# Performance work log

Measured on AMD Instinct MI355X. Metric: run time of the kernel, lower is better.

The kernel has to match this reference:

```python
"""Hybrid decoder trunk with parallel, gated token mixers (Griffin-style merge).

Each of the DEPTH layers computes
  h = RMSNorm(x)
  one combined input projection h @ w_in whose columns are partitioned among
    A: chunked gMLP spatial gating (4 channel groups, 128x128 causal position-mixing matrix per group)
    B: sliding-window GQA (window 128, 8 q heads / 2 kv heads, per-head attention sinks, partial rotary)
    C: gated DeltaNet (4 heads, short causal conv on q/k/v, per-head decay, WY-chunked delta rule)
    and the three per-channel sigmoid gate pre-activations (one D_MODEL-wide gate per branch)
  each branch -> D_MODEL via its own projection, merged = sum_i sigmoid(gate_i) * branch_i
  x = x + merged @ w_out
  x = x + SwiGLU(RMSNorm(x))
followed by one final RMSNorm.

Inputs: x (BATCH, SEQ, D_MODEL) float32, positions (BATCH, SEQ) int32, per-layer parameters
stacked on a leading DEPTH axis. Output: (BATCH, SEQ, D_MODEL).
"""
import jax
import jax.numpy as jnp
from jax import lax
import numpy as np

D_MODEL = 1024
BATCH = 2
SEQ = 8192
DEPTH = 2

MIX_WIDTH = D_MODEL // 2
N_BRANCH = 3
NORM_EPS = 1e-6

SGU_GROUPS = 4
SGU_CHUNK = 128
SGU_WIDTH = MIX_WIDTH
SGU_GROUP_DIM = SGU_WIDTH // SGU_GROUPS

SWA_HEADS = 8
SWA_KV_HEADS = 2
SWA_HEAD_DIM = MIX_WIDTH // SWA_HEADS
SWA_GROUP = SWA_HEADS // SWA_KV_HEADS
WINDOW = 128
ROPE_THETA = 500000.0
ROPE_DIM = SWA_HEAD_DIM // 4

DN_HEADS = 4
DN_HEAD_DIM = MIX_WIDTH // DN_HEADS
DN_CONV = 4
DN_CHUNK = 64

D_FF = ((8 * D_MODEL // 3 + 255) // 256) * 256

IN_WIDTHS = (SGU_WIDTH, SGU_WIDTH,
             SWA_HEADS * SWA_HEAD_DIM, SWA_KV_HEADS * SWA_HEAD_DIM, SWA_KV_HEADS * SWA_HEAD_DIM,
             3 * MIX_WIDTH, MIX_WIDTH, DN_HEADS, DN_HEADS,
             N_BRANCH * D_MODEL)
IN_COLS = sum(IN_WIDTHS)


def rmsnorm(x, g):
    xf = x.astype(jnp.float32)
    y = xf * lax.rsqrt(jnp.mean(xf * xf, axis=-1, keepdims=True) + NORM_EPS)
    return (y * g.astype(jnp.float32)).astype(x.dtype)


def layernorm(x, g, b):
    xf = x.astype(jnp.float32)
    xc = xf - jnp.mean(xf, axis=-1, keepdims=True)
    y = xc * lax.rsqrt(jnp.mean(xc * xc, axis=-1, keepdims=True) + NORM_EPS)
    return (y * g.astype(jnp.float32) + b.astype(jnp.float32)).astype(x.dtype)


def l2norm(x):
    return x * lax.rsqrt(jnp.sum(x * x, axis=-1, keepdims=True) + NORM_EPS)


def split_columns(t):
    parts, start = [], 0
    for w in IN_WIDTHS:
        parts.append(t[..., start:start + w])
        start += w
    return parts


def rotary_tables(positions):
    inv_freq = ROPE_THETA ** (-jnp.arange(0, ROPE_DIM, 2, dtype=jnp.float32) / ROPE_DIM)
    ang = positions.astype(jnp.float32)[..., None] * inv_freq
    return jnp.cos(ang)[:, :, None, :], jnp.sin(ang)[:, :, None, :]


def apply_partial_rope(x, cos, sin):
    half = ROPE_DIM // 2
    x1, x2, rest = x[..., :half], x[..., half:ROPE_DIM], x[..., ROPE_DIM:]
    c, s = cos.astype(x.dtype), sin.astype(x.dtype)
    return jnp.concatenate([x1 * c - x2 * s, x2 * c + x1 * s, rest], axis=-1)


def spatial_gating(u, v, ln_g, ln_b, w_s, b_s):
    B_, S_ = u.shape[:2]
    nc = S_ // SGU_CHUNK
    vn = layernorm(v, ln_g, ln_b).reshape(B_, nc, SGU_CHUNK, SGU_GROUPS, SGU_GROUP_DIM)
    causal = jnp.tril(jnp.ones((SGU_CHUNK, SGU_CHUNK), dtype=bool))
    w_causal = jnp.where(causal, w_s, 0.0).astype(vn.dtype)
    mixed = jnp.einsum('gts,bnsgc->bntgc', w_causal, vn) + b_s.T.astype(vn.dtype)[None, None, :, :, None]
    return u * mixed.reshape(B_, S_, SGU_WIDTH)


def sliding_window_attention(q, k, v, sinks, cos, sin):
    B_, S_ = q.shape[:2]
    nc = S_ // WINDOW
    q = apply_partial_rope(q, cos, sin) * (SWA_HEAD_DIM ** -0.5)
    k = apply_partial_rope(k, cos, sin)
    qb = q.reshape(B_, nc, WINDOW, SWA_KV_HEADS, SWA_GROUP, SWA_HEAD_DIM)

    def band(t):
        cur = t.reshape(B_, nc, WINDOW, SWA_KV_HEADS, SWA_HEAD_DIM)
        prev = jnp.concatenate([jnp.zeros_like(cur[:, :1]), cur[:, :-1]], axis=1)
        return jnp.concatenate([prev, cur], axis=2)

    kb, vb = band(k), band(v)
    logits = jnp.einsum('bnqkgd,bnskd->bnkgqs', qb, kb).astype(jnp.float32)
    qi = jnp.arange(WINDOW)[:, None]
    sj = jnp.arange(2 * WINDOW)[None, :]
    diff = qi + WINDOW - sj
    in_band = (diff >= 0) & (diff < WINDOW)
    valid = (jnp.arange(nc) > 0)[:, None, None] | (sj >= WINDOW)[None]
    mask = in_band[None] & valid
    logits = jnp.where(mask[None, :, None, None], logits, -jnp.inf)
    sink = jnp.broadcast_to(sinks.astype(jnp.float32).reshape(1, 1, SWA_KV_HEADS, SWA_GROUP, 1, 1),
                            logits.shape[:-1] + (1,))
    probs = jax.nn.softmax(jnp.concatenate([logits, sink], axis=-1), axis=-1)[..., :-1]
    out = jnp.einsum('bnkgqs,bnskd->bnqkgd', probs.astype(vb.dtype), vb)
    return out.reshape(B_, S_, SWA_HEADS * SWA_HEAD_DIM)


def causal_short_conv(x, w):
    S_ = x.shape[1]
    xp = jnp.pad(x, ((0, 0), (DN_CONV - 1, 0), (0, 0)))
    out = xp[:, 0:S_] * w[0]
    for i in range(1, DN_CONV):
        out = out + xp[:, i:i + S_] * w[i]
    return jax.nn.silu(out)


def gated_deltanet(qkv, z, beta_logit, a_logit, conv_w, a_log, dt_bias, norm_g):
    B_, S_ = qkv.shape[:2]
    in_dtype = qkv.dtype
    nt = S_ // DN_CHUNK
    H, hd, C = DN_HEADS, DN_HEAD_DIM, DN_CHUNK
    qkv = causal_short_conv(qkv, conv_w).astype(jnp.float32)
    q = l2norm(qkv[..., :MIX_WIDTH].reshape(B_, S_, H, hd)) * (hd ** -0.5)
    k = l2norm(qkv[..., MIX_WIDTH:2 * MIX_WIDTH].reshape(B_, S_, H, hd))
    v = qkv[..., 2 * MIX_WIDTH:].reshape(B_, S_, H, hd)
    beta = jax.nn.sigmoid(beta_logit.astype(jnp.float32))
    g = -jnp.exp(a_log.astype(jnp.float32)) * jax.nn.softplus(a_logit.astype(jnp.float32) + dt_bias.astype(jnp.float32))

    def to_chunks(t):
        t = t.reshape((B_, nt, C) + t.shape[2:])
        return jnp.swapaxes(jnp.swapaxes(t, 0, 1), 2, 3)

    q, k, v, beta, g = to_chunks(q), to_chunks(k), to_chunks(v), to_chunks(beta), to_chunks(g)
    gc = jnp.cumsum(g, axis=-1)
    tril = jnp.tril(jnp.ones((C, C), dtype=bool))
    strict = jnp.tril(jnp.ones((C, C), dtype=bool), -1)
    decay = jnp.exp(jnp.where(tril, gc[..., :, None] - gc[..., None, :], -jnp.inf))
    k_beta = k * beta[..., None]
    lower = jnp.where(strict, jnp.einsum('nbhid,nbhjd->nbhij', k_beta, k) * decay, 0.0)
    a_mat = lower + jnp.eye(C, dtype=jnp.float32)
    rhs = jnp.concatenate([v * beta[..., None], k_beta * jnp.exp(gc)[..., None]], axis=-1)
    sol = lax.linalg.triangular_solve(a_mat, rhs, left_side=True, lower=True, unit_diagonal=True)
    u_c, w_c = sol[..., :hd], sol[..., hd:]
    attn = jnp.einsum('nbhid,nbhjd->nbhij', q, k) * decay
    q_dec = q * jnp.exp(gc)[..., None]
    k_dec = k * jnp.exp(gc[..., -1:] - gc)[..., None]
    c_dec = jnp.exp(gc[..., -1])

    def step(state, xs):
        qd, wc, uc, at, kd, cd = xs
        v_new = uc - jnp.einsum('bhcd,bhde->bhce', wc, state)
        o_c = jnp.einsum('bhcd,bhde->bhce', qd, state) + jnp.einsum('bhij,bhje->bhie', at, v_new)
        state = state * cd[..., None, None] + jnp.einsum('bhcd,bhce->bhde', kd, v_new)
        return state, o_c

    state0 = jnp.zeros((B_, H, hd, hd), dtype=jnp.float32)
    _, o = lax.scan(step, state0, (q_dec, w_c, u_c, attn, k_dec, c_dec))
    o = jnp.swapaxes(jnp.swapaxes(o, 0, 1), 2, 3).reshape(B_, S_, H, hd)
    o = rmsnorm(o, norm_g) * jax.nn.silu(z.astype(jnp.float32).reshape(B_, S_, H, hd))
    return o.reshape(B_, S_, MIX_WIDTH).astype(in_dtype)


def setup_inputs(seed: int = 0) -> dict:
    key = jax.random.key(seed)
    ks = jax.random.split(key, 20)
    f32 = jnp.float32

    def nrm(k, shape, scale):
        return jax.random.normal(k, shape, dtype=f32) * scale

    dt = jnp.exp(jax.random.uniform(ks[11], (DEPTH, DN_HEADS), dtype=f32,
                                    minval=np.log(1e-3), maxval=np.log(1e-1)))
    return {
        'x': nrm(ks[0], (BATCH, SEQ, D_MODEL), 1.0),
        'positions': jnp.broadcast_to(jnp.arange(SEQ, dtype=jnp.int32), (BATCH, SEQ)),
        'attn_norm': 1.0 + nrm(ks[1], (DEPTH, D_MODEL), 0.02),
        'w_in': nrm(ks[2], (DEPTH, D_MODEL, IN_COLS), D_MODEL ** -0.5),
        'sgu_ln_g': 1.0 + nrm(ks[3], (DEPTH, SGU_WIDTH), 0.02),
        'sgu_ln_b': nrm(ks[4], (DEPTH, SGU_WIDTH), 0.02),
        'sgu_w': nrm(ks[5], (DEPTH, SGU_GROUPS, SGU_CHUNK, SGU_CHUNK), SGU_CHUNK ** -0.5),
        'sgu_b': 1.0 + nrm(ks[6], (DEPTH, SGU_GROUPS, SGU_CHUNK), 0.02),
        'attn_sinks': nrm(ks[7], (DEPTH, SWA_HEADS), 0.5),
        'dn_conv_w': nrm(ks[8], (DEPTH, DN_CONV, 3 * MIX_WIDTH), DN_CONV ** -0.5),
        'dn_a_log': jnp.log(jax.random.uniform(ks[9], (DEPTH, DN_HEADS), dtype=f32, minval=1.0, maxval=16.0)),
        'dn_dt_bias': dt + jnp.log(-jnp.expm1(-dt)),
        'dn_norm': 1.0 + nrm(ks[10], (DEPTH, DN_HEAD_DIM), 0.02),
        'w_branch': nrm(ks[12], (DEPTH, N_BRANCH, MIX_WIDTH, D_MODEL), MIX_WIDTH ** -0.5),
        'w_out': nrm(ks[13], (DEPTH, D_MODEL, D_MODEL), D_MODEL ** -0.5),
        'ffn_norm': 1.0 + nrm(ks[14], (DEPTH, D_MODEL), 0.02),
        'w_gate_up': nrm(ks[15], (DEPTH, D_MODEL, 2 * D_FF), D_MODEL ** -0.5),
        'w_down': nrm(ks[16], (DEPTH, D_FF, D_MODEL), D_FF ** -0.5),
        'final_norm': 1.0 + nrm(ks[17], (D_MODEL,), 0.02),
    }


def reference(x, positions, attn_norm, w_in, sgu_ln_g, sgu_ln_b, sgu_w, sgu_b, attn_sinks,
              dn_conv_w, dn_a_log, dn_dt_bias, dn_norm, w_branch, w_out, ffn_norm,
              w_gate_up, w_down, final_norm):
    B_, S_ = x.shape[:2]
    cos, sin = rotary_tables(positions)
    for layer in range(DEPTH):
        h = rmsnorm(x, attn_norm[layer])
        proj = jnp.einsum('bsd,dc->bsc', h, w_in[layer])
        u_a, v_a, q_b, k_b, v_b, qkv_c, z_c, beta_c, a_c, gate_pre = split_columns(proj)
        out_a = spatial_gating(jax.nn.gelu(u_a), jax.nn.gelu(v_a), sgu_ln_g[layer], sgu_ln_b[layer],
                               sgu_w[layer], sgu_b[layer])
        out_b = sliding_window_attention(q_b.reshape(B_, S_, SWA_HEADS, SWA_HEAD_DIM),
                                         k_b.reshape(B_, S_, SWA_KV_HEADS, SWA_HEAD_DIM),
                                         v_b.reshape(B_, S_, SWA_KV_HEADS, SWA_HEAD_DIM),
                                         attn_sinks[layer], cos, sin)
        out_c = gated_deltanet(qkv_c, z_c, beta_c, a_c, dn_conv_w[layer], dn_a_log[layer],
                               dn_dt_bias[layer], dn_norm[layer])
        branches = jnp.stack([out_a, out_b, out_c], axis=0)
        branch_d = jnp.einsum('nbsc,ncd->nbsd', branches, w_branch[layer])
        gates = jax.nn.sigmoid(gate_pre.reshape(B_, S_, N_BRANCH, D_MODEL))
        merged = jnp.einsum('bsnd,nbsd->bsd', gates, branch_d)
        x = x + jnp.einsum('bsd,de->bse', merged, w_out[layer])
        h2 = rmsnorm(x, ffn_norm[layer])
        gu = jnp.einsum('bsd,df->bsf', h2, w_gate_up[layer])
        x = x + jnp.einsum('bsf,fd->bsd', jax.nn.silu(gu[..., :D_FF]) * gu[..., D_FF:], w_down[layer])
    return rmsnorm(x, final_norm)
```

## Files before the change

### kernel.hip

```cpp
#include <hip/hip_runtime.h>
#include <hip/hip_cooperative_groups.h>
#include <cstdio>
#include <cstdint>
namespace cg = cooperative_groups;
namespace pg8 {
#define PG8_LAS __attribute__((address_space(3)))
typedef unsigned short bf16_t;
typedef short bf16x8 __attribute__((ext_vector_type(8)));
typedef float f32x4 __attribute__((ext_vector_type(4)));
typedef unsigned u32x4 __attribute__((ext_vector_type(4)));
constexpr int BM = 256, BK = 64, HALF = 128, HTB = HALF * BK * 2  , STAGE_BYTES = 8 * HTB, NXCD = 8, WGM = 8;

__host__ __device__ __forceinline__ int lds_byte(int r, int c) { const int st = (r >> 4) * 2 + (c >> 5), rr = r & 15, cc = c & 31, ob = rr * 64 + cc * 2; return st * 1024 + (ob ^ (((ob >> 9) & 1) << 5)); }
__host__ __device__ __forceinline__ void stage_rc(int b, int& R, int& C) { const int st = b / 1024, sb = b % 1024, swz = sb ^ (((sb >> 9) & 1) << 5); R = (st >> 1) * 16 + swz / 64; C = (st & 1) * 32 + (swz % 64) / 2; }
__host__ __device__ __forceinline__ int perm32(int rho) { const int n = rho >> 4, i = rho & 15; return 8 * (i >> 2) + 4 * n + (i & 3); }

struct Unit { int pm, pn, idx; };
struct Gemm { const bf16_t* A; const bf16_t* Bt; int M, N, K; };

struct StaticOrder {
    int nM, nN, nwg, G, c;
    __host__ __device__ void init(int M, int N, int G_, int c_) { nM = M / BM; nN = N / BM; nwg = nM * nN; G = G_; c = c_; }
    __host__ __device__ bool next(int i, Unit& u) const {
        const long L = (long)i * G + c; if (L >= nwg) return false;
        int wgid = (int)L; { const int q = nwg / NXCD, r = nwg % NXCD, xcd = wgid % NXCD, off = wgid / NXCD; wgid = (xcd < r ? xcd * (q + 1) : r * (q + 1) + (xcd - r) * q) + off; }
        const int nig = WGM * nN, gid = wgid / nig, fm = gid * WGM, gsz = (nM - fm) < WGM ? (nM - fm) : WGM;
        u.pm = fm + ((wgid % nig) % gsz); u.pn = (wgid % nig) / gsz; u.idx = i; return true;
    }
    __device__ __forceinline__ void a_ready(const Unit&) const {}
    __device__ __forceinline__ void done(const Unit&) const {}
};

typedef float f32x2 __attribute__((ext_vector_type(2)));
typedef __bf16 bf16v2 __attribute__((ext_vector_type(2)));
typedef unsigned u32x2 __attribute__((ext_vector_type(2)));
__device__ __forceinline__ unsigned pk2(float lo, float hi) { f32x2 v = {lo, hi}; bf16v2 r = __builtin_convertvector(v, bf16v2); return __builtin_bit_cast(unsigned, r); }
__device__ __forceinline__ float bflo(unsigned w) { return __uint_as_float(w << 16); }
__device__ __forceinline__ float bfhi(unsigned w) { return __uint_as_float(w & 0xffff0000u); }
__device__ __forceinline__ float fast_sigmoid(float x) { return __builtin_amdgcn_rcpf(1.0f + __expf(-x)); }
__device__ __forceinline__ float gelu_tanh(float x) { const float u = 1.5957691216f * (x + 0.044715f * x * x * x); return x * fast_sigmoid(u); }
constexpr float NORM_EPS = 1e-6f;
__device__ __forceinline__ float row_rstd(const float* rowsq, int row) {
    const f32x4* p = (const f32x4*)(rowsq + (size_t)row * 16); const f32x4 a = p[0], b = p[1], c = p[2], d = p[3];
    const float s = ((a.x + a.y) + (a.z + a.w)) + ((b.x + b.y) + (b.z + b.w)) + ((c.x + c.y) + (c.z + c.w)) + ((d.x + d.y) + (d.z + d.w));
    return __builtin_amdgcn_rsqf(s * (1.0f / 1024.0f) + NORM_EPS);
}
constexpr int LRS_OFF = STAGE_BYTES, LRS_MAX_UNITS = 8;
template <class Sched> __device__ __forceinline__ void prep_rstd(PG8_LAS unsigned char* lds, const Sched& S, const float* rowsq) {
    PG8_LAS float* t = (PG8_LAS float*)(lds + LRS_OFF); Unit u;
#pragma unroll 1
    for (int i = 0; i < LRS_MAX_UNITS; ++i) { if (!S.next(i, u)) break; if (threadIdx.x < 256) t[i * 256 + threadIdx.x] = row_rstd(rowsq, u.pm * BM + threadIdx.x); asm volatile("" ::: "memory"); }
    __syncthreads();
}
struct EpiProj {
    static constexpr bool PERM = true, AFTER_DRAIN = false;
    bf16_t *uv, *qkvb, *qkvc, *z; const PG8_LAS float* lrs; float* ba;
    __device__ __forceinline__ void operator()(const f32x4 (&acc)[2][2][4][2], const Unit& u, int wr, int wc, int fr, int fq) const {
        const int pn = u.pn; bf16_t* base; int ldc, colt; bool act = false;
        if (pn == 15) {
            if (wc == 0 && fq == 0) {
#pragma unroll
                for (int ai = 0; ai < 2; ++ai)
#pragma unroll
                    for (int m = 0; m < 4; ++m) { const int rl = wr * 64 + fr + ai * HALF + m * 16; const float rs = lrs[u.idx * 256 + rl]; float* bp = ba + (size_t)(u.pm * BM + rl) * 8;
                        *(f32x4*)bp = acc[ai][0][m][0] * rs; *(f32x4*)(bp + 4) = acc[ai][0][m][1] * rs; } }
            return; }
        if (pn < 4) { base = uv; ldc = 1024; colt = pn * 256; act = true; }
        else if (pn < 7) { base = qkvb; ldc = 768; colt = (pn - 4) * 256; }
        else if (pn < 13) { base = qkvc; ldc = 1536; colt = (pn - 7) * 256; }
        else { base = z; ldc = 512; colt = (pn - 13) * 256; }
        const int row0 = u.pm * BM + wr * 64 + fr, col0 = colt + wc * 32 + 8 * fq;
#pragma unroll
        for (int ai = 0; ai < 2; ++ai)
#pragma unroll
            for (int m = 0; m < 4; ++m) { const int row = row0 + ai * HALF + m * 16; const float rs = lrs[u.idx * 256 + (row - u.pm * BM)]; bf16_t* rowp = base + (size_t)row * ldc + col0;
#pragma unroll
                for (int bj = 0; bj < 2; ++bj) { f32x4 v0 = acc[ai][bj][m][0] * rs, v1 = acc[ai][bj][m][1] * rs;
                    if (act) {
#pragma unroll
                        for (int j = 0; j < 4; ++j) { v0[j] = gelu_tanh(v0[j]); v1[j] = gelu_tanh(v1[j]); } }
                    u32x4 w; w.x = pk2(v0[0], v0[1]); w.y = pk2(v0[2], v0[3]); w.z = pk2(v1[0], v1[1]); w.w = pk2(v1[2], v1[3]);
                    *(u32x4*)(rowp + bj * HALF) = w; } }
    }
};
struct EpiSig {
    static constexpr bool PERM = true, AFTER_DRAIN = false;
    bf16_t* sig; const PG8_LAS float* lrs;
    __device__ __forceinline__ void operator()(const f32x4 (&acc)[2][2][4][2], const Unit& u, int wr, int wc, int fr, int fq) const {
        const int row0 = u.pm * BM + wr * 64 + fr, col0 = u.pn * BM + wc * 32 + 8 * fq;
#pragma unroll
        for (int ai = 0; ai < 2; ++ai)
#pragma unroll
            for (int m = 0; m < 4; ++m) { const int row = row0 + ai * HALF + m * 16; const float rs = lrs[u.idx * 256 + (row - u.pm * BM)]; bf16_t* rowp = sig + (size_t)row * 1024 + col0;
#pragma unroll
                for (int bj = 0; bj < 2; ++bj) { f32x4 v0 = acc[ai][bj][m][0] * rs, v1 = acc[ai][bj][m][1] * rs;
#pragma unroll
                    for (int j = 0; j < 4; ++j) { v0[j] = fast_sigmoid(v0[j]); v1[j] = fast_sigmoid(v1[j]); }
                    u32x4 w; w.x = pk2(v0[0], v0[1]); w.y = pk2(v0[2], v0[3]); w.z = pk2(v1[0], v1[1]); w.w = pk2(v1[2], v1[3]);
                    *(u32x4*)(rowp + bj * HALF) = w; } }
    }
};
template <bool ACCUM> struct EpiMerge {
    static constexpr bool PERM = true, AFTER_DRAIN = false;
    const bf16_t* sig; bf16_t* mg;
    __device__ __forceinline__ void operator()(const f32x4 (&acc)[2][2][4][2], const Unit& u, int wr, int wc, int fr, int fq) const {
        const int row0 = u.pm * BM + wr * 64 + fr, col0 = u.pn * BM + wc * 32 + 8 * fq;
#pragma unroll
        for (int ai = 0; ai < 2; ++ai)
#pragma unroll
            for (int m = 0; m < 4; ++m) { const size_t off = (size_t)(row0 + ai * HALF + m * 16) * 1024 + col0;
#pragma unroll
                for (int bj = 0; bj < 2; ++bj) { const u32x4 s = *(const u32x4*)(sig + off + bj * HALF);
                    f32x4 v0 = acc[ai][bj][m][0], v1 = acc[ai][bj][m][1];
                    v0[0] *= bflo(s.x); v0[1] *= bfhi(s.x); v0[2] *= bflo(s.y); v0[3] *= bfhi(s.y); v1[0] *= bflo(s.z); v1[1] *= bfhi(s.z); v1[2] *= bflo(s.w); v1[3] *= bfhi(s.w);
                    if (ACCUM) { const u32x4 o = *(const u32x4*)(mg + off + bj * HALF);
                        v0[0] += bflo(o.x); v0[1] += bfhi(o.x); v0[2] += bflo(o.y); v0[3] += bfhi(o.y); v1[0] += bflo(o.z); v1[1] += bfhi(o.z); v1[2] += bflo(o.w); v1[3] += bfhi(o.w); }
                    u32x4 w; w.x = pk2(v0[0], v0[1]); w.y = pk2(v0[2], v0[3]); w.z = pk2(v1[0], v1[1]); w.w = pk2(v1[2], v1[3]); *(u32x4*)(mg + off + bj * HALF) = w; } }
    }
};
template <bool F32OUT> struct EpiResid {
    static constexpr bool PERM = true, AFTER_DRAIN = false;
    bf16_t* xb; float* rowsq; float* xout;
    __device__ __forceinline__ void operator()(const f32x4 (&acc)[2][2][4][2], const Unit& u, int wr, int wc, int fr, int fq) const {
        const int row0 = u.pm * BM + wr * 64 + fr, col0 = u.pn * BM + wc * 32 + 8 * fq;
#pragma unroll
        for (int ai = 0; ai < 2; ++ai)
#pragma unroll
            for (int m = 0; m < 4; ++m) { const int row = row0 + ai * HALF + m * 16; const size_t off = (size_t)row * 1024 + col0; float ss = 0.f;
#pragma unroll
                for (int bj = 0; bj < 2; ++bj) { const u32x4 xo = *(const u32x4*)(xb + off + bj * HALF);
                    f32x4 v0 = acc[ai][bj][m][0], v1 = acc[ai][bj][m][1];
                    v0[0] += bflo(xo.x); v0[1] += bfhi(xo.x); v0[2] += bflo(xo.y); v0[3] += bfhi(xo.y); v1[0] += bflo(xo.z); v1[1] += bfhi(xo.z); v1[2] += bflo(xo.w); v1[3] += bfhi(xo.w);
                    if (F32OUT) { *(f32x4*)(xout + off + bj * HALF) = v0; *(f32x4*)(xout + off + bj * HALF + 4) = v1; }
                    else { u32x4 w; w.x = pk2(v0[0], v0[1]); w.y = pk2(v0[2], v0[3]); w.z = pk2(v1[0], v1[1]); w.w = pk2(v1[2], v1[3]); *(u32x4*)(xb + off + bj * HALF) = w; }
                    ss += ((v0[0] * v0[0] + v0[1] * v0[1]) + (v0[2] * v0[2] + v0[3] * v0[3])) + ((v1[0] * v1[0] + v1[1] * v1[1]) + (v1[2] * v1[2] + v1[3] * v1[3])); }
                ss += __shfl_xor(ss, 16); ss += __shfl_xor(ss, 32);
                if (fq == 0) rowsq[(size_t)row * 16 + u.pn * 4 + wc] = ss; }
    }
};
struct EpiGU {
    static constexpr bool PERM = true, AFTER_DRAIN = false;
    bf16_t* hid; const PG8_LAS float* lrs;
    __device__ __forceinline__ void operator()(const f32x4 (&acc)[2][2][4][2], const Unit& u, int wr, int wc, int fr, int fq) const {
        const int row0 = u.pm * BM + wr * 64 + fr, col0 = u.pn * HALF + wc * 32 + 8 * fq;
#pragma unroll
        for (int ai = 0; ai < 2; ++ai)
#pragma unroll
            for (int m = 0; m < 4; ++m) { const int row = row0 + ai * HALF + m * 16; const float rs = lrs[u.idx * 256 + (row - u.pm * BM)];
                float o[8];
#pragma unroll
                for (int n = 0; n < 2; ++n)
#pragma unroll
                    for (int j = 0; j < 4; ++j) { const float g = acc[ai][0][m][n][j] * rs, up = acc[ai][1][m][n][j] * rs; o[n * 4 + j] = g * fast_sigmoid(g) * up; }
                u32x4 w; w.x = pk2(o[0], o[1]); w.y = pk2(o[2], o[3]); w.z = pk2(o[4], o[5]); w.w = pk2(o[6], o[7]);
                *(u32x4*)(hid + (size_t)row * 2816 + col0) = w; }
    }
};

template <class Epi, class Sched, bool ALIGN_EPI = false, bool SP2 = false>
__device__ __forceinline__ void gemm_phase(PG8_LAS unsigned char* lds, const Gemm g, const Sched& S, const Epi& E) {
    int tid_ = threadIdx.x; asm volatile("" : "+v"(tid_));
    const int tid = tid_, wid = __builtin_amdgcn_readfirstlane(tid >> 6), lane = tid & 63, wr = wid >> 2, wc = wid & 3, fr = lane & 15, fq = lane >> 4;
    const int K = g.K, nt = K / BK;
    unsigned voffA[2], voffB[2];
#pragma unroll
    for (int i = 0; i < 2; ++i) { int R, C; stage_rc(tid * 16 + i * 8192, R, C); const int Rb = Epi::PERM ? ((R & ~31) + perm32(R & 31)) : R;
        voffA[i] = (unsigned)(R * K + C) * 2u; voffB[i] = (unsigned)(Rb * K + C) * 2u; }
    const size_t kstep = (size_t)(BK * 2);
    const size_t hstep = (size_t)HALF * K * 2;
    const size_t tstep = 2 * hstep;
    const unsigned ldsw = (unsigned)wid * 1024u;
    const int aoff = lds_byte(wr * 64 + fr, fq * 8), boff = lds_byte(wc * 32 + fr, fq * 8);
#define PG8_SA(b, h) (((b) * 2 + (h)) * HTB)
#define PG8_SB(b, h) ((4 + (b) * 2 + (h)) * HTB)
#define PG8_STAGE(bufoff, gbase, voff) do { _Pragma("unroll") for (int _i = 0; _i < 2; ++_i) \
        __builtin_amdgcn_global_load_lds((const unsigned*)((const char*)(gbase) + (voff)[_i]), (PG8_LAS unsigned*)(lds + (bufoff) + ldsw + _i * 8192), 16, 0, 0); } while (0)
#define PG8_LDA(dst, b, h) do { _Pragma("unroll") for (int m = 0; m < 4; ++m) _Pragma("unroll") for (int k = 0; k < 2; ++k) dst[m][k] = *(const PG8_LAS bf16x8*)(lds + PG8_SA(b, h) + aoff + m * 2048 + k * 1024); } while (0)
#define PG8_LDB(dst, b, h) do { _Pragma("unroll") for (int n = 0; n < 2; ++n) _Pragma("unroll") for (int k = 0; k < 2; ++k) dst[n][k] = *(const PG8_LAS bf16x8*)(lds + PG8_SB(b, h) + boff + n * 2048 + k * 1024); } while (0)
#define PG8_MMA(ai, bj, At, Bt) do { __builtin_amdgcn_s_setprio(1); _Pragma("unroll") for (int m = 0; m < 4; ++m) _Pragma("unroll") for (int n = 0; n < 2; ++n) _Pragma("unroll") for (int k = 0; k < 2; ++k) \
        acc[ai][bj][m][n] = __builtin_amdgcn_mfma_f32_16x16x32_bf16(Bt[n][k], At[m][k], acc[ai][bj][m][n], 0, 0, 0); __builtin_amdgcn_s_setprio(0); } while (0)
#define PG8_WAIT_V(n) asm volatile("s_waitcnt vmcnt(" #n ")" ::: "memory")
#define PG8_WAIT_L(n) asm volatile("s_waitcnt lgkmcnt(" #n ")" ::: "memory")
#define PG8_BAR __builtin_amdgcn_s_barrier()
#define PG8_SCHED __builtin_amdgcn_sched_barrier(0)
    Unit cur, nxt; int ui = 0;
    if (!S.next(0, cur)) return;
    f32x4 acc[2][2][4][2];
#pragma unroll
    for (int a = 0; a < 2; ++a)
#pragma unroll
        for (int b = 0; b < 2; ++b)
#pragma unroll
            for (int m = 0; m < 4; ++m)
#pragma unroll
                for (int n = 0; n < 2; ++n) acc[a][b][m][n] = (f32x4){0.f, 0.f, 0.f, 0.f};
    bf16x8 At[4][2], B0[2][2], B1[2][2];
    const char* cA = (const char*)g.A + (size_t)cur.pm * tstep; const char* cB = (const char*)g.Bt + (size_t)cur.pn * tstep;
    S.a_ready(cur);
    if constexpr (SP2) {
        PG8_STAGE(PG8_SB(0, 0), cB, voffB); PG8_STAGE(PG8_SB(0, 1), cB + hstep, voffB); PG8_STAGE(PG8_SA(0, 0), cA, voffA); PG8_STAGE(PG8_SA(0, 1), cA + hstep, voffA);
        if (wr == 1) PG8_BAR;
        PG8_WAIT_V(2); PG8_BAR;
        PG8_STAGE(PG8_SB(1, 0), cB + kstep, voffB); PG8_STAGE(PG8_SA(1, 0), cA + kstep, voffA); PG8_STAGE(PG8_SB(1, 1), cB + hstep + kstep, voffB);
        PG8_WAIT_V(6); PG8_BAR;
    } else {
        PG8_STAGE(PG8_SB(0, 0), cB, voffB); PG8_STAGE(PG8_SA(0, 0), cA, voffA); PG8_STAGE(PG8_SB(0, 1), cB + hstep, voffB); PG8_STAGE(PG8_SA(0, 1), cA + hstep, voffA);
        if (wr == 1) PG8_BAR;
        PG8_WAIT_V(4); PG8_BAR;
        PG8_STAGE(PG8_SB(1, 0), cB + kstep, voffB); PG8_STAGE(PG8_SA(1, 0), cA + kstep, voffA); PG8_STAGE(PG8_SB(1, 1), cB + hstep + kstep, voffB);
        PG8_WAIT_V(6); PG8_BAR;
    }
    for (;;) {
        const bool has_next = S.next(ui + 1, nxt);
        const char* nA = has_next ? (const char*)g.A + (size_t)nxt.pm * tstep : cA; const char* nB = has_next ? (const char*)g.Bt + (size_t)nxt.pn * tstep : cB;
        for (int t = 0; t < nt; t += 2) {
            const bool last = (t == nt - 2);
            const char* a1 = cA + (size_t)(t + 1) * kstep;
            const char* a2 = last ? nA : cA + (size_t)(t + 2) * kstep; const char* b2 = last ? nB : cB + (size_t)(t + 2) * kstep;
            const char* a3 = a2 + kstep; const char* b3 = b2 + kstep;
            if (last && has_next) S.a_ready(nxt);
            if constexpr (SP2) {
            PG8_LDB(B0, 0, 0); PG8_LDB(B1, 0, 1); PG8_SCHED; PG8_LDA(At, 0, 0); PG8_STAGE(PG8_SA(1, 1), a1 + hstep, voffA);
            PG8_WAIT_V(8); PG8_WAIT_L(0); PG8_BAR; PG8_MMA(0, 0, At, B0); PG8_MMA(0, 1, At, B1); PG8_BAR; PG8_SCHED;
            PG8_LDA(At, 0, 1); PG8_STAGE(PG8_SB(0, 0), b2, voffB); PG8_STAGE(PG8_SB(0, 1), b2 + hstep, voffB); PG8_STAGE(PG8_SA(0, 0), a2, voffA);
            PG8_WAIT_V(8); PG8_WAIT_L(0); PG8_BAR; PG8_MMA(1, 0, At, B0); PG8_MMA(1, 1, At, B1); PG8_BAR; PG8_SCHED;
            PG8_LDB(B0, 1, 0); PG8_LDB(B1, 1, 1); PG8_SCHED; PG8_LDA(At, 1, 0); PG8_STAGE(PG8_SA(0, 1), a2 + hstep, voffA);
            PG8_WAIT_V(8); PG8_WAIT_L(0); PG8_BAR; PG8_MMA(0, 0, At, B0); PG8_MMA(0, 1, At, B1); PG8_BAR; PG8_SCHED;
            PG8_LDA(At, 1, 1); PG8_STAGE(PG8_SB(1, 0), b3, voffB); PG8_STAGE(PG8_SB(1, 1), b3 + hstep, voffB); PG8_STAGE(PG8_SA(1, 0), a3, voffA);
            PG8_WAIT_V(8); PG8_WAIT_L(0); PG8_BAR; PG8_MMA(1, 0, At, B0); PG8_MMA(1, 1, At, B1); PG8_BAR; PG8_SCHED;
            } else {
            PG8_LDB(B0, 0, 0); PG8_SCHED; PG8_LDA(At, 0, 0); PG8_STAGE(PG8_SA(1, 1), a1 + hstep, voffA);
            PG8_WAIT_L(8); PG8_BAR; PG8_WAIT_L(0); PG8_MMA(0, 0, At, B0); PG8_BAR; PG8_SCHED;
            PG8_LDB(B1, 0, 1); PG8_STAGE(PG8_SB(0, 0), b2, voffB);
            PG8_BAR; PG8_WAIT_L(0); PG8_MMA(0, 1, At, B1); PG8_BAR;
            PG8_LDA(At, 0, 1); PG8_STAGE(PG8_SA(0, 0), a2, voffA);
            PG8_BAR; PG8_WAIT_L(0); PG8_MMA(1, 0, At, B0); PG8_BAR; PG8_SCHED;
            PG8_STAGE(PG8_SB(0, 1), b2 + hstep, voffB);
            PG8_WAIT_V(6); PG8_BAR; PG8_MMA(1, 1, At, B1); PG8_BAR;
            PG8_LDB(B0, 1, 0); PG8_SCHED; PG8_LDA(At, 1, 0); PG8_STAGE(PG8_SA(0, 1), a2 + hstep, voffA);
            PG8_WAIT_L(8); PG8_BAR; PG8_WAIT_L(0); PG8_MMA(0, 0, At, B0); PG8_BAR; PG8_SCHED;
            PG8_LDB(B1, 1, 1); PG8_STAGE(PG8_SB(1, 0), b3, voffB);
            PG8_BAR; PG8_WAIT_L(0); PG8_MMA(0, 1, At, B1); PG8_BAR;
            PG8_LDA(At, 1, 1); PG8_STAGE(PG8_SA(1, 0), a3, voffA);
            PG8_BAR; PG8_WAIT_L(0); PG8_MMA(1, 0, At, B0); PG8_BAR; PG8_SCHED;
            PG8_STAGE(PG8_SB(1, 1), b3 + hstep, voffB);
            PG8_WAIT_V(6); PG8_BAR; PG8_MMA(1, 1, At, B1); PG8_BAR;
            }
        }
        if constexpr (ALIGN_EPI) { if (wr == 0) PG8_BAR; }
        if constexpr (!Epi::AFTER_DRAIN) { E(acc, cur, wr, wc, fr, fq); S.done(cur); }
        if (!has_next) break;
#pragma unroll
        for (int a = 0; a < 2; ++a)
#pragma unroll
            for (int b = 0; b < 2; ++b)
#pragma unroll
                for (int m = 0; m < 4; ++m)
#pragma unroll
                    for (int n = 0; n < 2; ++n) acc[a][b][m][n] = (f32x4){0.f, 0.f, 0.f, 0.f};
        cur = nxt; cA = nA; cB = nB; ++ui;
        if constexpr (ALIGN_EPI) { if (wr == 1) PG8_BAR; }
    }
    PG8_WAIT_V(0);
    if constexpr (!ALIGN_EPI) { if (wr == 0) PG8_BAR; }
    PG8_BAR;
    if constexpr (Epi::AFTER_DRAIN) { E.fused(acc, cur, wr, wc, fr, fq, lds, wid, lane); S.done(cur); }
#undef PG8_SA
#undef PG8_SB
#undef PG8_STAGE
#undef PG8_LDA
#undef PG8_LDB
#undef PG8_MMA
#undef PG8_WAIT_V
#undef PG8_WAIT_L
#undef PG8_BAR
#undef PG8_SCHED
}
}

#ifndef USE_CG_SYNC
#define USE_CG_SYNC 0
#endif
constexpr int NWAVES = 8, NTHR = 512;
constexpr int TT = 16384, SEQ = 8192, DM = 1024, DEPTH = 2, INC = 6920, DFF = 2816;
constexpr int C_QKVC = 1792, C_BETA = 3840, C_GATE = 3848;
constexpr int NMIX = 3840, NMIXP = 4096;
constexpr size_t MiB = 1u << 20, KiB = 1u << 10;
constexpr size_t WS_CTL = 0, CTL_ZERO_BYTES = 64 * KiB;
constexpr size_t WS_ROWSQ = 1 * MiB;
constexpr size_t WS_BA = 2 * MiB;
constexpr size_t WS_CD = 2 * MiB + 512 * KiB;
constexpr size_t WS_WBA = WS_CD + 64 * KiB;
constexpr size_t WS_SGUW = 2 * MiB + 768 * KiB;
constexpr size_t WS_WIN = 3 * MiB;
constexpr size_t WS_WG = WS_WIN + 4096 * 1024 * 2;
constexpr size_t WS_WBR = WS_WG + 3072 * 1024 * 2;
constexpr size_t WS_WOUT = WS_WBR + 3 * 1024 * 512 * 2;
constexpr size_t WS_XB = 22 * MiB;
constexpr size_t WS_UV = 54 * MiB;
constexpr size_t WS_QKVB = 86 * MiB;
constexpr size_t WS_WGU = WS_QKVB;
constexpr size_t WS_WDN = WS_QKVB + 5632 * 1024 * 2;
constexpr size_t WS_QKVC = 110 * MiB;
constexpr size_t WS_BR = WS_QKVC;
constexpr size_t WS_Z = 158 * MiB;
constexpr size_t WS_DN = 174 * MiB;
constexpr size_t WS_HID = 110 * MiB;
constexpr size_t WS_END = 246 * MiB;
static_assert(WS_WOUT + 1024 * 1024 * 2 <= WS_XB && WS_WDN + 1024 * 2816 * 2 <= WS_QKVC && WS_HID + (size_t)TT * DFF * 2 <= WS_END && WS_DN + 1024 * 72 * KiB <= WS_END, "ws map");
constexpr int DN_TASK_BYTES = 73728, DN_OFF_W = 0, DN_OFF_QD = 16384, DN_OFF_AT = 32768, DN_OFF_KD = 40960, DN_OFF_U = 57344;
constexpr int LDS_BYTES = 163840, MISC_OFF = LDS_BYTES - 256;

#define LAS __attribute__((address_space(3)))
typedef unsigned short bf16;
typedef float f32x4 __attribute__((ext_vector_type(4)));
typedef float f32x16 __attribute__((ext_vector_type(16)));
typedef short bf16x8 __attribute__((ext_vector_type(8)));
typedef unsigned u32x4 __attribute__((ext_vector_type(4)));
typedef unsigned u32x2 __attribute__((ext_vector_type(2)));
using pg8::pk2; using pg8::bflo; using pg8::bfhi; using pg8::fast_sigmoid; using pg8::NORM_EPS;
#define MFMA32(a, b, c) __builtin_amdgcn_mfma_f32_32x32x16_bf16((a), (b), (c), 0, 0, 0)
__device__ __forceinline__ int crow(int reg, int h) { return (reg & 3) + 8 * (reg >> 2) + 4 * h; }
__device__ __forceinline__ bf16x8 pack_step(const f32x16& x, int s) {
    u32x4 p; p.x = pk2(x[8 * s], x[8 * s + 1]); p.y = pk2(x[8 * s + 2], x[8 * s + 3]); p.z = pk2(x[8 * s + 4], x[8 * s + 5]); p.w = pk2(x[8 * s + 6], x[8 * s + 7]);
    return __builtin_bit_cast(bf16x8, p);
}
__device__ __forceinline__ float wave_sum(float v) {
#pragma unroll
    for (int o = 1; o < 64; o <<= 1) v += __shfl_xor(v, o);
    return v;
}
__device__ __forceinline__ f32x16 zero16() { f32x16 z; for (int i = 0; i < 16; ++i) z[i] = 0.f; return z; }

struct Params {
    const float* x; const int* pos; const float* attn_norm; const float* w_in; const float* sgu_ln_g; const float* sgu_ln_b; const float* sgu_w; const float* sgu_b;
    const float* sinks; const float* conv_w; const float* a_log; const float* dt_bias; const float* dn_norm; const float* w_branch; const float* w_out; const float* ffn_norm;
    const float* w_gate_up; const float* w_down; const float* final_norm;
    float* out; unsigned char* ws; int ph_lo, ph_hi;
};
struct Frame { LAS unsigned char* lds; int tid, lane, wave, vb, G; };

constexpr int TR_SCR = 64 * 68 * 4;
template <int MAP> __device__ __forceinline__ void transpose_item(const float* W, int ldw, int ncol0, int K, int N, const float* kscale, bf16* WT, LAS float* scr, int item, int lane) {
    const int nblk = N / 64, kb = item / nblk, nb = item % nblk, k0 = 64 * kb, n0 = 64 * nb, r4 = lane >> 4, c4 = lane & 15;
    f32x4 v[16];
#pragma unroll
    for (int i = 0; i < 16; ++i) v[i] = *(const f32x4*)(W + (size_t)(k0 + 4 * i + r4) * ldw + ncol0 + n0 + 4 * c4);
    if (kscale) {
#pragma unroll
        for (int i = 0; i < 16; ++i) v[i] = v[i] * kscale[k0 + 4 * i + r4]; }
#pragma unroll
    for (int i = 0; i < 16; ++i) { const int r = 4 * i + r4; *(LAS f32x4*)(scr + r * 68 + ((4 * c4 + 4 * (r >> 3)) & 63)) = v[i]; }
    asm volatile("s_waitcnt lgkmcnt(0)" ::: "memory");
    const int kc = lane & 7, nn = lane >> 3;
#pragma unroll
    for (int j = 0; j < 8; ++j) { const int n = nn + 8 * j; const LAS float* sp = scr + (8 * kc) * 68 + ((n + 4 * kc) & 63);
        u32x4 o; o.x = pk2(sp[0 * 68], sp[1 * 68]); o.y = pk2(sp[2 * 68], sp[3 * 68]); o.z = pk2(sp[4 * 68], sp[5 * 68]); o.w = pk2(sp[6 * 68], sp[7 * 68]);
        const int gn = n0 + n; int dr = gn;
        if (MAP == 1) { const int f = gn < DFF ? gn : gn - DFF; dr = (f >> 7) * 256 + (gn < DFF ? 0 : 128) + (f & 127); }
        *(u32x4*)(WT + (size_t)dr * K + k0 + 8 * kc) = o; }
    asm volatile("s_waitcnt lgkmcnt(0)" ::: "memory");
}
__device__ __forceinline__ void p0_attn_weights(const Frame& F, const Params& P, int l) {
    LAS float* scr = (LAS float*)(F.lds + F.wave * TR_SCR);
    const int gw = F.vb * NWAVES + F.wave, NGW = F.G * NWAVES;
    const float* win = P.w_in + (size_t)l * DM * INC; const float* an = P.attn_norm + l * DM;
    constexpr int I_MIX = 16 * (NMIX / 64), I_G = 16 * (3072 / 64), I_BR = 8 * 16, I_O = 16 * 16, NIT = I_MIX + I_G + 3 * I_BR + I_O;
#pragma unroll 1
    for (int it = gw; it < NIT; it += NGW) {
        int r = it;
        if (r < I_MIX) { transpose_item<0>(win, INC, 0, DM, NMIX, an, (bf16*)(P.ws + WS_WIN), scr, r, F.lane); continue; } r -= I_MIX;
        if (r < I_G) { transpose_item<0>(win, INC, C_GATE, DM, 3072, an, (bf16*)(P.ws + WS_WG), scr, r, F.lane); continue; } r -= I_G;
        if (r < 3 * I_BR) { const int n = r / I_BR; transpose_item<0>(P.w_branch + ((size_t)l * 3 + n) * 512 * 1024, 1024, 0, 512, 1024, nullptr, (bf16*)(P.ws + WS_WBR) + (size_t)n * 1024 * 512, scr, r % I_BR, F.lane); continue; } r -= 3 * I_BR;
        transpose_item<0>(P.w_out + (size_t)l * DM * DM, DM, 0, DM, DM, nullptr, (bf16*)(P.ws + WS_WOUT), scr, r, F.lane);
    }
    const int gt = F.vb * NTHR + F.tid, NGT = F.G * NTHR;
    bf16* wpad = (bf16*)(P.ws + WS_WIN) + (size_t)NMIX * DM;
    for (int i = gt; i < 8 * DM; i += NGT) { const int c = i >> 10, k = i & 1023; wpad[i] = (bf16)(pk2(win[(size_t)k * INC + C_BETA + c] * an[k], 0.f) & 0xffffu); }
    for (int i = gt; i < 248 * DM / 8; i += NGT) ((u32x4*)(wpad + 8 * DM))[i] = (u32x4){0u, 0u, 0u, 0u};
    bf16* sw = (bf16*)(P.ws + WS_SGUW); const float* sgw = P.sgu_w + (size_t)l * 4 * 128 * 128;
    for (int i = gt; i < 4 * 128 * 128 / 2; i += NGT) { const int e = 2 * i, s = e & 127, t = (e >> 7) & 127; const float a = s <= t ? sgw[e] : 0.f, b = (s + 1) <= t ? sgw[e + 1] : 0.f; ((unsigned*)sw)[i] = pk2(a, b); }
}
__device__ __forceinline__ void p0_ffn_weights(const Frame& F, const Params& P, int l) {
    LAS float* scr = (LAS float*)(F.lds + F.wave * TR_SCR);
    const int gw = F.vb * NWAVES + F.wave, NGW = F.G * NWAVES;
    constexpr int I_GU = 16 * (2 * DFF / 64), I_DN = (DFF / 64) * 16, NIT = I_GU + I_DN;
#pragma unroll 1
    for (int it = gw; it < NIT; it += NGW) {
        if (it < I_GU) transpose_item<1>(P.w_gate_up + (size_t)l * DM * 2 * DFF, 2 * DFF, 0, DM, 2 * DFF, P.ffn_norm + l * DM, (bf16*)(P.ws + WS_WGU), scr, it, F.lane);
        else transpose_item<0>(P.w_down + (size_t)l * DFF * DM, DM, 0, DFF, DM, nullptr, (bf16*)(P.ws + WS_WDN), scr, it - I_GU, F.lane);
    }
}
__device__ __forceinline__ void p0_input(const Frame& F, const Params& P) {
    const int gw = F.vb * NWAVES + F.wave, NGW = F.G * NWAVES;
    bf16* xb = (bf16*)(P.ws + WS_XB); float* rowsq = (float*)(P.ws + WS_ROWSQ);
    for (int m = gw; m < TT; m += NGW) {
        const f32x4* xr = (const f32x4*)(P.x + (size_t)m * DM) + F.lane; float s = 0.f;
        unsigned long long* o8 = (unsigned long long*)(xb + (size_t)m * DM) + F.lane;
#pragma unroll
        for (int j = 0; j < 4; ++j) { const f32x4 v = xr[64 * j]; s += (v.x * v.x + v.y * v.y) + (v.z * v.z + v.w * v.w); o8[64 * j] = (unsigned long long)pk2(v.x, v.y) | ((unsigned long long)pk2(v.z, v.w) << 32); }
        s = wave_sum(s);
        if (F.lane < 16) rowsq[(size_t)m * 16 + F.lane] = F.lane == 0 ? s : 0.f;
    }
}
__device__ __forceinline__ void sgu_task(const Frame& F, const Params& P, int l, int task) {
    const int g = task & 3, cb = task >> 2, m0 = cb * 128;
    const bf16* uv = (const bf16*)(P.ws + WS_UV); bf16* bra = (bf16*)(P.ws + WS_BR);
    LAS bf16* vnT = (LAS bf16*)F.lds;
    const int r = F.tid >> 2, qq = F.tid & 3;
    { const bf16* vrow = uv + (size_t)(m0 + r) * 1024 + 512 + qq * 128; float s = 0.f, s2 = 0.f;
#pragma unroll
      for (int j = 0; j < 16; ++j) { const u32x4 w = *(const u32x4*)(vrow + 8 * j); const float a0 = bflo(w.x), a1 = bfhi(w.x), a2 = bflo(w.y), a3 = bfhi(w.y), a4 = bflo(w.z), a5 = bfhi(w.z), a6 = bflo(w.w), a7 = bfhi(w.w);
          s += ((a0 + a1) + (a2 + a3)) + ((a4 + a5) + (a6 + a7)); s2 += ((a0 * a0 + a1 * a1) + (a2 * a2 + a3 * a3)) + ((a4 * a4 + a5 * a5) + (a6 * a6 + a7 * a7)); }
      s += __shfl_xor(s, 1); s += __shfl_xor(s, 2); s2 += __shfl_xor(s2, 1); s2 += __shfl_xor(s2, 2);
      const float mean = s * (1.f / 512.f); float var = s2 * (1.f / 512.f) - mean * mean; var = var > 0.f ? var : 0.f; const float rstd = __builtin_amdgcn_rsqf(var + NORM_EPS);
      const bf16* vg = uv + (size_t)(m0 + r) * 1024 + 512 + g * 128 + qq * 32; const float* lg = P.sgu_ln_g + l * 512 + g * 128 + qq * 32; const float* lb = P.sgu_ln_b + l * 512 + g * 128 + qq * 32;
#pragma unroll
      for (int j = 0; j < 4; ++j) { const u32x4 w = *(const u32x4*)(vg + 8 * j); const float a[8] = {bflo(w.x), bfhi(w.x), bflo(w.y), bfhi(w.y), bflo(w.z), bfhi(w.z), bflo(w.w), bfhi(w.w)};
#pragma unroll
          for (int i = 0; i < 8; ++i) { const int c = qq * 32 + 8 * j + i; const float y = (a[i] - mean) * rstd * lg[8 * j + i] + lb[8 * j + i]; vnT[c * 136 + r] = (bf16)(pk2(y, 0.f) & 0xffffu); } }
    }
    __syncthreads();
    const int lr = F.lane & 31, h = F.lane >> 5, ct = F.wave >> 1;
    const bf16* sw = (const bf16*)(P.ws + WS_SGUW) + (size_t)g * 128 * 128;
#pragma unroll
    for (int t2 = 0; t2 < 2; ++t2) { const int tt = 2 * (F.wave & 1) + t2; f32x16 acc = zero16();
        for (int ks = 0; ks < 2 * (tt + 1); ++ks) {
            const bf16x8 a = *(const LAS bf16x8*)(vnT + (32 * ct + lr) * 136 + 16 * ks + 8 * h);
            const bf16x8 b = *(const bf16x8*)(sw + (size_t)(32 * tt + lr) * 128 + 16 * ks + 8 * h);
            acc = MFMA32(a, b, acc); }
        const int t = 32 * tt + lr; const float bias = P.sgu_b[l * 512 + g * 128 + t];
#pragma unroll
        for (int gq = 0; gq < 4; ++gq) { const int c0 = 32 * ct + 8 * gq + 4 * h; const u32x2 uu = *(const u32x2*)(uv + (size_t)(m0 + t) * 1024 + g * 128 + c0);
            u32x2 o; o.x = pk2(bflo(uu.x) * (acc[4 * gq] + bias), bfhi(uu.x) * (acc[4 * gq + 1] + bias)); o.y = pk2(bflo(uu.y) * (acc[4 * gq + 2] + bias), bfhi(uu.y) * (acc[4 * gq + 3] + bias));
            *(u32x2*)(bra + (size_t)(m0 + t) * 512 + g * 128 + c0) = o; } }
    __syncthreads();
}

__device__ __forceinline__ void swa_task(const Frame& F, const Params& P, int l, int task) {
    const int kvh = task & 1, cb = task >> 1, nq = cb & 63, m0 = cb * 128;
    const bf16* qkvb = (const bf16*)(P.ws + WS_QKVB); bf16* brb = (bf16*)(P.ws + WS_BR) + (size_t)TT * 512;
    LAS bf16* Qs = (LAS bf16*)F.lds;
    LAS bf16* Ks = (LAS bf16*)(F.lds + 73728);
    LAS bf16* VT = (LAS bf16*)(F.lds + 110592);
    for (int i = F.tid; i < 4096; i += NTHR) { const int g = i >> 10, r = (i >> 3) & 127, c8 = i & 7; if (c8 < 2) continue;
        const u32x4 w = *(const u32x4*)(qkvb + (size_t)(m0 + r) * 768 + (kvh * 4 + g) * 64 + c8 * 8);
        u32x4 o; o.x = pk2(bflo(w.x) * 0.125f, bfhi(w.x) * 0.125f); o.y = pk2(bflo(w.y) * 0.125f, bfhi(w.y) * 0.125f); o.z = pk2(bflo(w.z) * 0.125f, bfhi(w.z) * 0.125f); o.w = pk2(bflo(w.w) * 0.125f, bfhi(w.w) * 0.125f);
        *(LAS u32x4*)(Qs + (g * 128 + r) * 72 + c8 * 8) = o; }
    const float invf[8] = {1.0f, 0.19392274474868576f, 0.03760603093086393f, 0.007292664737217109f, 0.001414213562373095f, 0.0002742481756762073f, 5.318295896944988e-05f, 1.031338537721246e-05f};
    { const int g = F.tid >> 7, r = F.tid & 127; const float pos = (float)P.pos[m0 + r];
      const bf16* src = qkvb + (size_t)(m0 + r) * 768 + (kvh * 4 + g) * 64; const u32x4 w1 = *(const u32x4*)src, w2 = *(const u32x4*)(src + 8);
      const float x1[8] = {bflo(w1.x), bfhi(w1.x), bflo(w1.y), bfhi(w1.y), bflo(w1.z), bfhi(w1.z), bflo(w1.w), bfhi(w1.w)}, x2[8] = {bflo(w2.x), bfhi(w2.x), bflo(w2.y), bfhi(w2.y), bflo(w2.z), bfhi(w2.z), bflo(w2.w), bfhi(w2.w)};
      float o1[8], o2[8];
#pragma unroll
      for (int i = 0; i < 8; ++i) { float sn, cs; sincosf(pos * invf[i], &sn, &cs); o1[i] = (x1[i] * cs - x2[i] * sn) * 0.125f; o2[i] = (x2[i] * cs + x1[i] * sn) * 0.125f; }
      u32x4 a, b; a.x = pk2(o1[0], o1[1]); a.y = pk2(o1[2], o1[3]); a.z = pk2(o1[4], o1[5]); a.w = pk2(o1[6], o1[7]); b.x = pk2(o2[0], o2[1]); b.y = pk2(o2[2], o2[3]); b.z = pk2(o2[4], o2[5]); b.w = pk2(o2[6], o2[7]);
      *(LAS u32x4*)(Qs + (g * 128 + r) * 72) = a; *(LAS u32x4*)(Qs + (g * 128 + r) * 72 + 8) = b; }
    for (int i = F.tid; i < 2048; i += NTHR) { const int s = i >> 3, c8 = i & 7; const bool ok = nq > 0 || s >= 128; const size_t row = (size_t)(m0 - 128 + s);
        u32x4 kw = {0u, 0u, 0u, 0u}, vw = {0u, 0u, 0u, 0u};
        if (ok) { if (c8 >= 2) kw = *(const u32x4*)(qkvb + row * 768 + 512 + kvh * 64 + c8 * 8); vw = *(const u32x4*)(qkvb + row * 768 + 640 + kvh * 64 + c8 * 8); }
        if (c8 >= 2) *(LAS u32x4*)(Ks + s * 72 + c8 * 8) = kw;
        const int p = (s & ~12) | ((s & 4) << 1) | ((s & 8) >> 1); const unsigned vv[4] = {vw.x, vw.y, vw.z, vw.w};
#pragma unroll
        for (int j = 0; j < 4; ++j) { VT[(c8 * 8 + 2 * j) * 264 + p] = (bf16)(vv[j] & 0xffffu); VT[(c8 * 8 + 2 * j + 1) * 264 + p] = (bf16)(vv[j] >> 16); } }
    if (F.tid < 256) { const int s = F.tid; const bool ok = nq > 0 || s >= 128; u32x4 a = {0u, 0u, 0u, 0u}, b = {0u, 0u, 0u, 0u};
        if (ok) { const size_t row = (size_t)(m0 - 128 + s); const float pos = (float)P.pos[row]; const bf16* src = qkvb + row * 768 + 512 + kvh * 64; const u32x4 w1 = *(const u32x4*)src, w2 = *(const u32x4*)(src + 8);
            const float x1[8] = {bflo(w1.x), bfhi(w1.x), bflo(w1.y), bfhi(w1.y), bflo(w1.z), bfhi(w1.z), bflo(w1.w), bfhi(w1.w)}, x2[8] = {bflo(w2.x), bfhi(w2.x), bflo(w2.y), bfhi(w2.y), bflo(w2.z), bfhi(w2.z), bflo(w2.w), bfhi(w2.w)};
            float o1[8], o2[8];
#pragma unroll
            for (int i = 0; i < 8; ++i) { float sn, cs; sincosf(pos * invf[i], &sn, &cs); o1[i] = x1[i] * cs - x2[i] * sn; o2[i] = x2[i] * cs + x1[i] * sn; }
            a.x = pk2(o1[0], o1[1]); a.y = pk2(o1[2], o1[3]); a.z = pk2(o1[4], o1[5]); a.w = pk2(o1[6], o1[7]); b.x = pk2(o2[0], o2[1]); b.y = pk2(o2[2], o2[3]); b.z = pk2(o2[4], o2[5]); b.w = pk2(o2[6], o2[7]); }
        *(LAS u32x4*)(Ks + s * 72) = a; *(LAS u32x4*)(Ks + s * 72 + 8) = b; }
    __syncthreads();
    const int lr = F.lane & 31, h = F.lane >> 5, g = F.wave >> 1, qh = F.wave & 1;
    const float sink = P.sinks[l * 8 + kvh * 4 + g];
#pragma unroll 1
    for (int q2 = 0; q2 < 2; ++q2) { const int qt = 2 * qh + q2, q0 = 32 * qt, qi = q0 + lr;
        bf16x8 bq[4];
#pragma unroll
        for (int ks = 0; ks < 4; ++ks) bq[ks] = *(const LAS bf16x8*)(Qs + (g * 128 + q0 + lr) * 72 + 16 * ks + 8 * h);
        f32x16 sc[5];
#pragma unroll
        for (int k5 = 0; k5 < 5; ++k5) { sc[k5] = zero16();
#pragma unroll
            for (int ks = 0; ks < 4; ++ks) { const bf16x8 a = *(const LAS bf16x8*)(Ks + (32 * (qt + k5) + lr) * 72 + 16 * ks + 8 * h); sc[k5] = MFMA32(a, bq[ks], sc[k5]); } }
        float mx = sink;
#pragma unroll
        for (int k5 = 0; k5 < 5; ++k5)
#pragma unroll
            for (int rg = 0; rg < 16; ++rg) { const int sj = 32 * (qt + k5) + crow(rg, h); const bool ok = sj >= qi + 1 && sj <= qi + 128 && (nq > 0 || sj >= 128);
                const float v = ok ? sc[k5][rg] : -INFINITY; sc[k5][rg] = v; mx = fmaxf(mx, v); }
        mx = fmaxf(mx, __shfl_xor(mx, 32));
        float sum = 0.f;
#pragma unroll
        for (int k5 = 0; k5 < 5; ++k5)
#pragma unroll
            for (int rg = 0; rg < 16; ++rg) { const float p = __expf(sc[k5][rg] - mx); sc[k5][rg] = p; sum += p; }
        sum += __shfl_xor(sum, 32); sum += __expf(sink - mx);
        const float inv = 1.0f / sum;
        f32x16 o[2] = {zero16(), zero16()};
#pragma unroll
        for (int k5 = 0; k5 < 5; ++k5)
#pragma unroll
            for (int s2 = 0; s2 < 2; ++s2) { const bf16x8 pb = pack_step(sc[k5], s2);
#pragma unroll
                for (int dt = 0; dt < 2; ++dt) { const bf16x8 a = *(const LAS bf16x8*)(VT + (32 * dt + lr) * 264 + 32 * (qt + k5) + 16 * s2 + 8 * h); o[dt] = MFMA32(a, pb, o[dt]); } }
        bf16* orow = brb + (size_t)(m0 + qi) * 512 + (kvh * 4 + g) * 64;
#pragma unroll
        for (int dt = 0; dt < 2; ++dt)
#pragma unroll
            for (int gq = 0; gq < 4; ++gq) { u32x2 w; w.x = pk2(o[dt][4 * gq] * inv, o[dt][4 * gq + 1] * inv); w.y = pk2(o[dt][4 * gq + 2] * inv, o[dt][4 * gq + 3] * inv);
                *(u32x2*)(orow + 32 * dt + 8 * gq + 4 * h) = w; }
    }
    __syncthreads();
}

__device__ __forceinline__ void dn_pre_task(const Frame& F, const Params& P, int l, int task) {
    const int hd = task & 3, cbn = task >> 2, b = cbn >> 7, n = cbn & 127, m0 = cbn * 64;
    const bf16* qkvc = (const bf16*)(P.ws + WS_QKVC); const float* ba = (const float*)(P.ws + WS_BA);
    unsigned char* outb = P.ws + WS_DN + (size_t)task * DN_TASK_BYTES;
    LAS bf16* qs = (LAS bf16*)F.lds;
    LAS bf16* ks = (LAS bf16*)(F.lds + 17408);
    LAS bf16* kT = (LAS bf16*)(F.lds + 34816);
    LAS bf16* vT = (LAS bf16*)(F.lds + 53248);
    LAS float* Lm = (LAS float*)(F.lds + 71680);
    LAS bf16* Tm = (LAS bf16*)(F.lds + 89088);
    LAS float* tg = (LAS float*)(F.lds + 98304);
    LAS float *tgc = tg + 64, *tbeta = tg + 128, *teg = tg + 192, *ted = tg + 256, *tsb = tg + 320;
    const int lr = F.lane & 31, h = F.lane >> 5;
    { const int t = F.tid >> 3, seg = F.tid & 7, c0 = seg * 16; const int row = m0 + t;
      const float beta = fast_sigmoid(ba[(size_t)row * 8 + hd]); const float xa = ba[(size_t)row * 8 + 4 + hd] + P.dt_bias[l * 4 + hd];
      const float sp = fmaxf(xa, 0.f) + __logf(1.0f + __expf(-fabsf(xa))); const float gt = -__expf(P.a_log[l * 4 + hd]) * sp;
      if (seg == 0) { tg[t] = gt; tbeta[t] = beta; }
#pragma unroll
      for (int part = 0; part < 3; ++part) { const int col0 = part * 512 + hd * 128 + c0; float acc[16];
#pragma unroll
          for (int i = 0; i < 16; ++i) acc[i] = 0.f;
#pragma unroll
          for (int tap = 0; tap < 4; ++tap) { const int sr = n * 64 + t - 3 + tap; if (sr >= 0) {
              const bf16* src = qkvc + (size_t)(b * SEQ + sr) * 1536 + col0; const u32x4 w1 = *(const u32x4*)src, w2 = *(const u32x4*)(src + 8);
              const float xv[16] = {bflo(w1.x), bfhi(w1.x), bflo(w1.y), bfhi(w1.y), bflo(w1.z), bfhi(w1.z), bflo(w1.w), bfhi(w1.w), bflo(w2.x), bfhi(w2.x), bflo(w2.y), bfhi(w2.y), bflo(w2.z), bfhi(w2.z), bflo(w2.w), bfhi(w2.w)};
              const f32x4* cw = (const f32x4*)(P.conv_w + ((size_t)l * 4 + tap) * 1536 + col0);
#pragma unroll
              for (int q = 0; q < 4; ++q) { const f32x4 w = cw[q]; acc[4 * q] += xv[4 * q] * w.x; acc[4 * q + 1] += xv[4 * q + 1] * w.y; acc[4 * q + 2] += xv[4 * q + 2] * w.z; acc[4 * q + 3] += xv[4 * q + 3] * w.w; } } }
          float ss = 0.f;
#pragma unroll
          for (int i = 0; i < 16; ++i) { acc[i] = acc[i] * fast_sigmoid(acc[i]); ss += acc[i] * acc[i]; }
          if (part < 2) { ss += __shfl_xor(ss, 1); ss += __shfl_xor(ss, 2); ss += __shfl_xor(ss, 4); const float rn = __builtin_amdgcn_rsqf(ss + NORM_EPS) * (part == 0 ? 0.08838834764831845f : 1.0f);
#pragma unroll
              for (int i = 0; i < 16; ++i) acc[i] *= rn; }
          else {
#pragma unroll
              for (int i = 0; i < 16; ++i) acc[i] *= beta; }
          unsigned pk[8];
#pragma unroll
          for (int i = 0; i < 8; ++i) pk[i] = pk2(acc[2 * i], acc[2 * i + 1]);
          if (part < 2) { LAS bf16* dst = (part == 0 ? qs : ks) + t * 136 + c0; *(LAS u32x4*)dst = (u32x4){pk[0], pk[1], pk[2], pk[3]}; *(LAS u32x4*)(dst + 8) = (u32x4){pk[4], pk[5], pk[6], pk[7]}; }
          if (part >= 1) { LAS bf16* dT = part == 1 ? kT : vT;
#pragma unroll
              for (int i = 0; i < 8; ++i) { dT[(c0 + 2 * i) * 72 + t] = (bf16)(pk[i] & 0xffffu); dT[(c0 + 2 * i + 1) * 72 + t] = (bf16)(pk[i] >> 16); } }
      }
    }
    __syncthreads();
    if (F.wave == 0) { float x = tg[F.lane];
#pragma unroll
        for (int o = 1; o < 64; o <<= 1) { const float y = __shfl_up(x, o); if (F.lane >= o) x += y; }
        const float gl = __shfl(x, 63); tgc[F.lane] = x; const float e = __expf(x); teg[F.lane] = e; ted[F.lane] = __expf(gl - x); tsb[F.lane] = tbeta[F.lane] * e;
        if (F.lane == 0) ((float*)(P.ws + WS_CD))[task] = __expf(gl); }
    __syncthreads();
    if (F.wave < 4) { const int it = F.wave >> 1, jt = F.wave & 1; f32x16 acc = zero16();
        if (jt <= it) {
#pragma unroll
            for (int s = 0; s < 8; ++s) { const bf16x8 a = *(const LAS bf16x8*)(ks + (32 * it + lr) * 136 + 16 * s + 8 * h), bb = *(const LAS bf16x8*)(ks + (32 * jt + lr) * 136 + 16 * s + 8 * h); acc = MFMA32(a, bb, acc); } }
        const int j = 32 * jt + lr; const float gj = tgc[j];
#pragma unroll
        for (int rg = 0; rg < 16; ++rg) { const int i = 32 * it + crow(rg, h); const float v = i > j ? tbeta[i] * acc[rg] * __expf(tgc[i] - gj) : 0.f; Lm[i * 68 + j] = v; } }
    else { const int w4 = F.wave - 4, jt = w4 >> 1, ct = w4 & 1; f32x16 acc = zero16();
        if (jt <= ct) {
#pragma unroll
            for (int s = 0; s < 8; ++s) { const bf16x8 a = *(const LAS bf16x8*)(ks + (32 * jt + lr) * 136 + 16 * s + 8 * h), bb = *(const LAS bf16x8*)(qs + (32 * ct + lr) * 136 + 16 * s + 8 * h); acc = MFMA32(a, bb, acc); } }
        const int c = 32 * ct + lr; const float gcc = tgc[c];
#pragma unroll
        for (int rg = 0; rg < 16; ++rg) { const int jp = 32 * jt + crow(rg, h); acc[rg] = jp <= c ? acc[rg] * __expf(gcc - tgc[jp]) : 0.f; }
#pragma unroll
        for (int s = 0; s < 2; ++s) *(bf16x8*)(outb + DN_OFF_AT + ((ct * 4 + 2 * jt + s) * 64 + F.lane) * 16) = pack_step(acc, s); }
    __syncthreads();
    if (F.wave == 0) { LAS float* Tf = (LAS float*)(F.lds + 99840);
#pragma unroll 1
        for (int bi = 0; bi < 4; ++bi) { float rr[16];
#pragma unroll
            for (int ii = 0; ii < 16; ++ii) rr[ii] = (F.lane == 16 * bi + ii) ? 1.f : 0.f;
#pragma unroll 1
            for (int j = 0; j < 16 * bi; j += 4) { const float t0 = Tf[j * 64 + F.lane], t1 = Tf[(j + 1) * 64 + F.lane], t2 = Tf[(j + 2) * 64 + F.lane], t3 = Tf[(j + 3) * 64 + F.lane];
#pragma unroll
                for (int ii = 0; ii < 16; ++ii) { const f32x4 lv = *(const LAS f32x4*)(Lm + (16 * bi + ii) * 68 + j); rr[ii] -= (lv.x * t0 + lv.y * t1) + (lv.z * t2 + lv.w * t3); } }
#pragma unroll
            for (int ii = 0; ii < 16; ++ii) {
#pragma unroll
                for (int j4 = 0; j4 < ii; j4 += 4) { const f32x4 lv = *(const LAS f32x4*)(Lm + (16 * bi + ii) * 68 + 16 * bi + j4);
                    rr[ii] -= lv.x * rr[j4]; if (j4 + 1 < ii) rr[ii] -= lv.y * rr[j4 + 1]; if (j4 + 2 < ii) rr[ii] -= lv.z * rr[j4 + 2]; if (j4 + 3 < ii) rr[ii] -= lv.w * rr[j4 + 3]; }
                Tf[(16 * bi + ii) * 64 + F.lane] = rr[ii]; Tm[(16 * bi + ii) * 72 + F.lane] = (bf16)(pk2(rr[ii], 0.f) & 0xffffu); } } }
    else { for (int f = F.wave - 1; f < 32; f += 7) {
            if (f < 16) { const int mt = f >> 3, s = f & 7, c = 32 * mt + lr; const float e = teg[c];
                const u32x2 lo = *(const LAS u32x2*)(qs + c * 136 + 16 * s + 4 * h), hi = *(const LAS u32x2*)(qs + c * 136 + 16 * s + 8 + 4 * h);
                u32x4 o; o.x = pk2(bflo(lo.x) * e, bfhi(lo.x) * e); o.y = pk2(bflo(lo.y) * e, bfhi(lo.y) * e); o.z = pk2(bflo(hi.x) * e, bfhi(hi.x) * e); o.w = pk2(bflo(hi.y) * e, bfhi(hi.y) * e);
                *(u32x4*)(outb + DN_OFF_QD + ((mt * 8 + s) * 64 + F.lane) * 16) = o; }
            else { const int f2 = f - 16, dt = f2 >> 2, s = f2 & 3, d = 32 * dt + lr;
                const u32x2 lo = *(const LAS u32x2*)(kT + d * 72 + 16 * s + 4 * h), hi = *(const LAS u32x2*)(kT + d * 72 + 16 * s + 8 + 4 * h);
                const f32x4 e0 = *(const LAS f32x4*)(ted + 16 * s + 4 * h), e1 = *(const LAS f32x4*)(ted + 16 * s + 8 + 4 * h);
                u32x4 o; o.x = pk2(bflo(lo.x) * e0.x, bfhi(lo.x) * e0.y); o.y = pk2(bflo(lo.y) * e0.z, bfhi(lo.y) * e0.w); o.z = pk2(bflo(hi.x) * e1.x, bfhi(hi.x) * e1.y); o.w = pk2(bflo(hi.y) * e1.z, bfhi(hi.y) * e1.w);
                *(u32x4*)(outb + DN_OFF_KD + ((dt * 4 + s) * 64 + F.lane) * 16) = o; } } }
    __syncthreads();
    { const int it = F.wave >> 2, et = F.wave & 3; f32x16 acc = zero16();
#pragma unroll
      for (int s = 0; s < 4; ++s) { const bf16x8 a = *(const LAS bf16x8*)(Tm + (32 * it + lr) * 72 + 16 * s + 8 * h), bb = *(const LAS bf16x8*)(vT + (32 * et + lr) * 72 + 16 * s + 8 * h); acc = MFMA32(a, bb, acc); }
      u32x4 o0, o1; o0.x = pk2(acc[0], acc[1]); o0.y = pk2(acc[2], acc[3]); o0.z = pk2(acc[4], acc[5]); o0.w = pk2(acc[6], acc[7]); o1.x = pk2(acc[8], acc[9]); o1.y = pk2(acc[10], acc[11]); o1.z = pk2(acc[12], acc[13]); o1.w = pk2(acc[14], acc[15]);
      unsigned char* up = outb + DN_OFF_U + ((et * 2 + it) * 64 + F.lane) * 32; *(u32x4*)up = o0; *(u32x4*)(up + 16) = o1; }
    { const int dt = F.wave >> 1, it = F.wave & 1; f32x16 acc = zero16();
#pragma unroll
      for (int s = 0; s < 4; ++s) { const u32x4 kw = *(const LAS u32x4*)(kT + (32 * dt + lr) * 72 + 16 * s + 8 * h); const f32x4 e0 = *(const LAS f32x4*)(tsb + 16 * s + 8 * h), e1 = *(const LAS f32x4*)(tsb + 16 * s + 8 * h + 4);
          u32x4 aw; aw.x = pk2(bflo(kw.x) * e0.x, bfhi(kw.x) * e0.y); aw.y = pk2(bflo(kw.y) * e0.z, bfhi(kw.y) * e0.w); aw.z = pk2(bflo(kw.z) * e1.x, bfhi(kw.z) * e1.y); aw.w = pk2(bflo(kw.w) * e1.z, bfhi(kw.w) * e1.w);
          const bf16x8 bb = *(const LAS bf16x8*)(Tm + (32 * it + lr) * 72 + 16 * s + 8 * h); acc = MFMA32(__builtin_bit_cast(bf16x8, aw), bb, acc); }
#pragma unroll
      for (int s = 0; s < 2; ++s) *(bf16x8*)(outb + DN_OFF_W + ((it * 8 + 2 * dt + s) * 64 + F.lane) * 16) = pack_step(acc, s); }
    __syncthreads();
}
constexpr int SC_BUF = 49152;
#define SC_BARRIER() do { asm volatile("s_waitcnt lgkmcnt(0)" ::: "memory"); __builtin_amdgcn_s_barrier(); asm volatile("" ::: "memory"); } while (0)
__device__ __forceinline__ void dn_scan(const Frame& F, const Params& P, int bh, bool nostore = false) {
    const int b = bh >> 2, hd = bh & 3; const int es = F.wave;
    unsigned char* dn = P.ws + WS_DN; const float* cdv = (const float*)(P.ws + WS_CD);
#define task_of(n_) ((((b) * 128 + (n_)) << 2) | (hd))
#define SC_SRC(n_, i_) ((const u32x4*)(dn + (size_t)task_of(n_) * DN_TASK_BYTES + ((i_) < 4 ? 0 : ((i_) < 8 ? DN_OFF_KD - 16384 : DN_OFF_U - 32768))) + t4 + 256 * (i_))
    if (F.wave >= 4) {
        const int t4 = F.tid - 256; u32x4 R0[12], R1[12], R2[12]; LAS float* cdl = (LAS float*)(F.lds + 2 * SC_BUF);
        float C0 = cdv[task_of(1)], C1 = cdv[task_of(2)], C2 = cdv[task_of(3)];
        if (t4 == 0) cdl[0] = cdv[task_of(0)];
        { LAS u32x4* dst = (LAS u32x4*)F.lds;
#pragma unroll
          for (int i = 0; i < 12; ++i) R0[i] = *SC_SRC(0, i);
#pragma unroll
          for (int i = 0; i < 12; ++i) dst[t4 + 256 * i] = R0[i]; }
#pragma unroll
        for (int i = 0; i < 12; ++i) { R0[i] = *SC_SRC(1, i); R1[i] = *SC_SRC(2, i); R2[i] = *SC_SRC(3, i); }
        SC_BARRIER();
#define SC_LSTEP(R, C, n_) if ((n_) < 128) { if ((n_) + 1 < 128) { LAS u32x4* dst = (LAS u32x4*)(F.lds + (((n_) + 1) & 1) * SC_BUF); \
            _Pragma("unroll") for (int i = 0; i < 12; ++i) dst[t4 + 256 * i] = R[i]; if (t4 == 0) cdl[((n_) + 1) & 1] = C; } \
            if ((n_) + 4 < 128) { _Pragma("unroll") for (int i = 0; i < 12; ++i) R[i] = *SC_SRC((n_) + 4, i); C = cdv[task_of((n_) + 4)]; } \
            SC_BARRIER(); }
#pragma unroll
        for (int n = 0; n < 129; n += 3) { SC_LSTEP(R0, C0, n) SC_LSTEP(R1, C1, n + 1) SC_LSTEP(R2, C2, n + 2) }
#undef SC_LSTEP
    } else {
        f32x16 S[4] = {zero16(), zero16(), zero16(), zero16()};
        const LAS float* cdl = (const LAS float*)(F.lds + 2 * SC_BUF);
        SC_BARRIER();
#pragma unroll 1
        for (int n = 0; n < 128; ++n) {
            const LAS unsigned char* cur = F.lds + (n & 1) * SC_BUF; unsigned char* tb = dn + (size_t)task_of(n) * DN_TASK_BYTES;
            const float cd = cdl[n & 1];
            bf16x8 Sb[8], A[16];
#pragma unroll
            for (int i = 0; i < 16; ++i) A[i] = *(const LAS bf16x8*)(cur + (i * 64 + F.lane) * 16);
#pragma unroll
            for (int dt = 0; dt < 4; ++dt) { Sb[2 * dt] = pack_step(S[dt], 0); Sb[2 * dt + 1] = pack_step(S[dt], 1); }
            { unsigned char* hp = tb + (es < 2 ? 0 : DN_OFF_KD) + ((es & 1) * 8 * 64 + F.lane) * 16;
              if (!nostore) {
#pragma unroll
              for (int s = 0; s < 8; ++s) *(bf16x8*)(hp + s * 1024) = Sb[s]; } }
            __builtin_amdgcn_sched_barrier(0);
            f32x16 Pw[2] = {zero16(), zero16()};
#pragma unroll
            for (int s = 0; s < 8; ++s) { Pw[0] = MFMA32(A[s], Sb[s], Pw[0]); Pw[1] = MFMA32(A[8 + s], Sb[s], Pw[1]); }
            __builtin_amdgcn_sched_barrier(0);
            u32x4 uu[4];
#pragma unroll
            for (int i = 0; i < 4; ++i) uu[i] = *(const LAS u32x4*)(cur + 32768 + ((es * 2 + (i >> 1)) * 64 + F.lane) * 32 + (i & 1) * 16);
#pragma unroll
            for (int i = 0; i < 16; ++i) A[i] = *(const LAS bf16x8*)(cur + 16384 + (i * 64 + F.lane) * 16);
            __builtin_amdgcn_sched_barrier(0);
            bf16x8 Vb[4];
#pragma unroll
            for (int ct = 0; ct < 2; ++ct) { const unsigned uw[8] = {uu[2 * ct].x, uu[2 * ct].y, uu[2 * ct].z, uu[2 * ct].w, uu[2 * ct + 1].x, uu[2 * ct + 1].y, uu[2 * ct + 1].z, uu[2 * ct + 1].w}; f32x16 v;
#pragma unroll
                for (int p = 0; p < 8; ++p) { v[2 * p] = bflo(uw[p]) - Pw[ct][2 * p]; v[2 * p + 1] = bfhi(uw[p]) - Pw[ct][2 * p + 1]; }
                Vb[2 * ct] = pack_step(v, 0); Vb[2 * ct + 1] = pack_step(v, 1); }
            { unsigned char* vp = tb + DN_OFF_U + (es * 4 * 64 + F.lane) * 16;
              if (!nostore) {
#pragma unroll
              for (int s = 0; s < 4; ++s) *(bf16x8*)(vp + s * 1024) = Vb[s]; } }
#pragma unroll
            for (int dt = 0; dt < 4; ++dt) S[dt] = S[dt] * cd;
            __builtin_amdgcn_sched_barrier(0);
#pragma unroll
            for (int s = 0; s < 4; ++s)
#pragma unroll
                for (int dt = 0; dt < 4; ++dt) S[dt] = MFMA32(A[dt * 4 + s], Vb[s], S[dt]);
            SC_BARRIER();
        }
    }
#undef SC_SRC
#undef task_of
}
__device__ __forceinline__ void dn_out_task(const Frame& F, const Params& P, int l, int task) {
    const int hd = task & 3, cbn = task >> 2, m0 = cbn * 64; const int lr = F.lane & 31, h = F.lane >> 5, ct = F.wave >> 2, es = F.wave & 3;
    const unsigned char* tb = P.ws + WS_DN + (size_t)task * DN_TASK_BYTES; bf16* brc = (bf16*)(P.ws + WS_BR) + (size_t)2 * TT * 512; const bf16* z = (const bf16*)(P.ws + WS_Z);
    LAS float* ssq = (LAS float*)F.lds;
    f32x16 o = zero16();
    { const unsigned char* hp = tb + (es < 2 ? 0 : DN_OFF_KD) + ((es & 1) * 8 * 64 + F.lane) * 16;
#pragma unroll
      for (int s = 0; s < 8; ++s) { const bf16x8 a = *(const bf16x8*)(tb + DN_OFF_QD + ((ct * 8 + s) * 64 + F.lane) * 16), bb = *(const bf16x8*)(hp + s * 1024); o = MFMA32(a, bb, o); }
      const unsigned char* vp = tb + DN_OFF_U + (es * 4 * 64 + F.lane) * 16;
#pragma unroll
      for (int s = 0; s < 4; ++s) { const bf16x8 a = *(const bf16x8*)(tb + DN_OFF_AT + ((ct * 4 + s) * 64 + F.lane) * 16), bb = *(const bf16x8*)(vp + s * 1024); o = MFMA32(a, bb, o); } }
    float q[16];
#pragma unroll
    for (int rg = 0; rg < 16; ++rg) { float v = o[rg] * o[rg]; v += __shfl_xor(v, 1); v += __shfl_xor(v, 2); v += __shfl_xor(v, 4); v += __shfl_xor(v, 8); v += __shfl_xor(v, 16); q[rg] = v; }
    if (lr == 0) {
#pragma unroll
        for (int rg = 0; rg < 16; ++rg) ssq[(ct * 4 + es) * 32 + crow(rg, h)] = q[rg]; }
    __syncthreads();
    const int e = hd * 128 + es * 32 + lr; const float gn = P.dn_norm[l * 128 + es * 32 + lr];
#pragma unroll
    for (int rg = 0; rg < 16; ++rg) { const int r = crow(rg, h); const float tot = (ssq[(ct * 4 + 0) * 32 + r] + ssq[(ct * 4 + 1) * 32 + r]) + (ssq[(ct * 4 + 2) * 32 + r] + ssq[(ct * 4 + 3) * 32 + r]);
        const float rs = __builtin_amdgcn_rsqf(tot * (1.f / 128.f) + NORM_EPS); const size_t idx = (size_t)(m0 + 32 * ct + r) * 512 + e;
        const float zz = __uint_as_float(((unsigned)z[idx]) << 16); brc[idx] = (bf16)(pk2(o[rg] * rs * gn * (zz * fast_sigmoid(zz)), 0.f) & 0xffffu); }
    __syncthreads();
}
__device__ __forceinline__ void final_norm(const Frame& F, const Params& P) {
    const int gw = F.vb * NWAVES + F.wave, NGW = F.G * NWAVES; const float* rowsq = (const float*)(P.ws + WS_ROWSQ);
    f32x4 gn[4];
#pragma unroll
    for (int j = 0; j < 4; ++j) gn[j] = ((const f32x4*)P.final_norm)[F.lane + 64 * j];
    for (int m = gw; m < TT; m += NGW) { float sq = F.lane < 16 ? rowsq[(size_t)m * 16 + F.lane] : 0.f; sq = wave_sum(sq); const float rs = __builtin_amdgcn_rsqf(sq * (1.f / 1024.f) + NORM_EPS);
        f32x4* xr = (f32x4*)(P.out + (size_t)m * DM) + F.lane;
#pragma unroll
        for (int j = 0; j < 4; ++j) xr[64 * j] = xr[64 * j] * rs * gn[j]; }
}

#define RLX_AGENT __ATOMIC_RELAXED, __HIP_MEMORY_SCOPE_AGENT
#define XB_TMO      128
#define XB_XCNT(j)  (256  + 64 * (j))
#define XB_XSUB(j)  (1280 + 64 * (j))
#define XB_XGEN(j)  (2304 + 64 * (j))
#define XB_TOP      3328
#define XB_TOPGEN   3392
#define XCD_BAR_WORDS 3456
#define XB_SPIN_CAP (1u << 18)

__device__ __forceinline__ unsigned xb_ld(unsigned* p)              { return __hip_atomic_load(p, __ATOMIC_RELAXED, __HIP_MEMORY_SCOPE_AGENT); }
__device__ __forceinline__ unsigned xb_add(unsigned* p, unsigned v) { return __hip_atomic_fetch_add(p, v, __ATOMIC_RELAXED, __HIP_MEMORY_SCOPE_AGENT); }
__device__ __forceinline__ unsigned xb_xcc_id() { return (unsigned)__builtin_amdgcn_s_getreg((3 << 11) | 20) & 0xFu; }
#define XB_SPIN(cond, bar) do { unsigned _sp = 0; while (cond) { __builtin_amdgcn_s_sleep(1); \
    if ((++_sp & 255u) == 0u) { if (xb_ld(&(bar)[XB_TMO])) break; if (_sp > XB_SPIN_CAP) { atomicAdd(&(bar)[XB_TMO], 1u); break; } } } } while (0)

struct XcdBarrier {
    unsigned* bar; unsigned x;
    volatile LAS unsigned* st;
};

__device__ __forceinline__ XcdBarrier xcd_barrier_post(unsigned* bar, volatile LAS unsigned* st) {
    XcdBarrier b; b.bar = bar; b.x = xb_xcc_id(); b.st = st;
    if (threadIdx.x == 0) (void)xb_add(&bar[XB_XCNT(b.x)], 1u);
    return b;
}
__device__ __forceinline__ void xcd_barrier_complete(unsigned* bar, unsigned x, unsigned& nloc, unsigned& nx) {
    const unsigned G = gridDim.x * gridDim.y * gridDim.z;
    unsigned sum, cnt, mine, sp = 0u;
    for (;;) {
        sum = 0u; cnt = 0u; mine = 0u;
#pragma unroll
        for (unsigned j = 0; j < 16; ++j) { const unsigned c = xb_ld(&bar[XB_XCNT(j)]); sum += c; cnt += (c > 0u) ? 1u : 0u; mine = (j == x) ? c : mine; }
        if (sum == G) break;
        __builtin_amdgcn_s_sleep(1);
        if ((++sp & 255u) == 0u) { if (xb_ld(&bar[XB_TMO])) break; if (sp > XB_SPIN_CAP) { atomicAdd(&bar[XB_TMO], 1u); break; } }
    }
    nloc = mine > 0u ? mine : 1u; nx = cnt > 0u ? cnt : 1u;
}

__device__ __forceinline__ void xcd_barrier(const XcdBarrier& b) {
    asm volatile("s_waitcnt vmcnt(0)" ::: "memory");
    __syncthreads();
    if (threadIdx.x == 0) {
        unsigned* bar = b.bar;
        __builtin_amdgcn_s_waitcnt(0);
        unsigned nloc = b.st[0], nx = b.st[1];
        if (nloc == 0u) { xcd_barrier_complete(bar, b.x, nloc, nx); b.st[0] = nloc; b.st[1] = nx; }
        const unsigned old = xb_add(&bar[XB_XSUB(b.x)], 1u);
        const unsigned gen = old / nloc;
        if (old + 1u == (gen + 1u) * nloc) {
            __builtin_amdgcn_fence(__ATOMIC_RELEASE, "agent");
            asm volatile("s_waitcnt vmcnt(0)" ::: "memory");
            const unsigned og = xb_add(&bar[XB_TOP], 1u);
            const unsigned tg = og / nx;
            if (og + 1u == (tg + 1u) * nx) xb_add(&bar[XB_TOPGEN], 1u);
            else XB_SPIN(xb_ld(&bar[XB_TOPGEN]) == tg, bar);
            __builtin_amdgcn_fence(__ATOMIC_ACQUIRE, "agent");
            xb_add(&bar[XB_XGEN(b.x)], 1u);
            asm volatile("s_waitcnt vmcnt(0)" ::: "memory");
        } else {
            XB_SPIN(xb_ld(&bar[XB_XGEN(b.x)]) == gen, bar);
            __builtin_amdgcn_fence(__ATOMIC_ACQUIRE, "agent");
            asm volatile("s_waitcnt vmcnt(0)" ::: "memory");
        }
    }
    __syncthreads();
}

constexpr int PH_PER_LAYER = 9, N_PHASES = DEPTH * PH_PER_LAYER + 1;
__device__ __forceinline__ void run_phase(const Frame& F0, const Params& P0, int ph, int sub = 0) {
    Frame F = F0; Params P = P0; asm volatile("" : "+v"(F.tid)); F.lane = F.tid & 63; F.wave = __builtin_amdgcn_readfirstlane(F.tid >> 6);
    { size_t zoff = 0; asm volatile("" : "+s"(zoff)); P.ws = P0.ws + zoff; }
    const int l = ph / PH_PER_LAYER, k = ph % PH_PER_LAYER;
    unsigned char* ws = P.ws; const float* rowsq = (const float*)(ws + WS_ROWSQ); const LAS float* lrs = (const LAS float*)(F.lds + pg8::LRS_OFF);
    if (ph == N_PHASES - 1) { final_norm(F, P); return; }
#ifdef ONLY_K
    if (k != ONLY_K) return;
#endif
    switch (k) {
    case 0: p0_attn_weights(F, P, l); if (l == 0) p0_input(F, P); break;
    case 1: {
        pg8::Gemm g{(const pg8::bf16_t*)(ws + WS_XB), (const pg8::bf16_t*)(ws + WS_WIN), TT, NMIXP, DM}; pg8::StaticOrder S; S.init(TT, NMIXP, F.G, (int)blockIdx.x);
        pg8::EpiProj E{(pg8::bf16_t*)(ws + WS_UV), (pg8::bf16_t*)(ws + WS_QKVB), (pg8::bf16_t*)(ws + WS_QKVC), (pg8::bf16_t*)(ws + WS_Z), lrs, (float*)(ws + WS_BA)};
        pg8::prep_rstd(F.lds, S, rowsq);
        pg8::gemm_phase<pg8::EpiProj, pg8::StaticOrder, true, true>(F.lds, g, S, E); } break;
    case 2: for (int t = F.vb; t < 1024; t += F.G) dn_pre_task(F, P, l, t); break;
    case 3: { const int sb = (int)blockIdx.x; if (sb < 8) { if (!(sub & 2)) dn_scan(F, P, sb, (sub & 16) != 0); }
              else if (!(sub & 1)) { const int nb = F.G - 8; for (int t = sb - 8; t < 768; t += nb) { if (t < 256) { if (!(sub & 4)) swa_task(F, P, l, t); } else if (!(sub & 8)) sgu_task(F, P, l, t - 256); } } } break;
    case 4: for (int t = F.vb; t < 1024; t += F.G) dn_out_task(F, P, l, t); p0_ffn_weights(F, P, l); break;
    case 5: {
#pragma unroll 1
        for (int n = 0; n < 3; ++n) {
            { pg8::Gemm g{(const pg8::bf16_t*)(ws + WS_XB), (const pg8::bf16_t*)(ws + WS_WG) + (size_t)n * 1024 * 1024, TT, DM, DM}; pg8::StaticOrder S; S.init(TT, DM, F.G, (int)blockIdx.x);
              pg8::EpiSig E{(pg8::bf16_t*)(ws + WS_UV), lrs}; if (n == 0) pg8::prep_rstd(F.lds, S, rowsq); pg8::gemm_phase<pg8::EpiSig, pg8::StaticOrder, true, true>(F.lds, g, S, E); }
            __syncthreads();
            { pg8::Gemm g{(const pg8::bf16_t*)(ws + WS_BR) + (size_t)n * TT * 512, (const pg8::bf16_t*)(ws + WS_WBR) + (size_t)n * 1024 * 512, TT, DM, 512}; pg8::StaticOrder S; S.init(TT, DM, F.G, (int)blockIdx.x);
              if (n == 0) { pg8::EpiMerge<false> E{(const pg8::bf16_t*)(ws + WS_UV), (pg8::bf16_t*)(ws + WS_DN)}; pg8::gemm_phase<pg8::EpiMerge<false>, pg8::StaticOrder, true, true>(F.lds, g, S, E); }
              else { pg8::EpiMerge<true> E{(const pg8::bf16_t*)(ws + WS_UV), (pg8::bf16_t*)(ws + WS_DN)}; pg8::gemm_phase<pg8::EpiMerge<true>, pg8::StaticOrder, true, true>(F.lds, g, S, E); } }
            __syncthreads();
        } } break;
    case 6: { pg8::Gemm g{(const pg8::bf16_t*)(ws + WS_DN), (const pg8::bf16_t*)(ws + WS_WOUT), TT, DM, DM}; pg8::StaticOrder S; S.init(TT, DM, F.G, (int)blockIdx.x);
        pg8::EpiResid<false> E{(pg8::bf16_t*)(ws + WS_XB), (float*)(ws + WS_ROWSQ), nullptr}; pg8::gemm_phase<pg8::EpiResid<false>, pg8::StaticOrder, true, true>(F.lds, g, S, E); } break;
    case 7: { pg8::Gemm g{(const pg8::bf16_t*)(ws + WS_XB), (const pg8::bf16_t*)(ws + WS_WGU), TT, 2 * DFF, DM}; pg8::StaticOrder S; S.init(TT, 2 * DFF, F.G, (int)blockIdx.x);
        pg8::EpiGU E{(pg8::bf16_t*)(ws + WS_HID), lrs}; pg8::prep_rstd(F.lds, S, rowsq); pg8::gemm_phase<pg8::EpiGU, pg8::StaticOrder, true, true>(F.lds, g, S, E); } break;
    case 8: { pg8::Gemm g{(const pg8::bf16_t*)(ws + WS_HID), (const pg8::bf16_t*)(ws + WS_WDN), TT, DM, DFF}; pg8::StaticOrder S; S.init(TT, DM, F.G, (int)blockIdx.x);
        if (l < DEPTH - 1) { pg8::EpiResid<false> E{(pg8::bf16_t*)(ws + WS_XB), (float*)(ws + WS_ROWSQ), nullptr}; pg8::gemm_phase<pg8::EpiResid<false>, pg8::StaticOrder, true, true>(F.lds, g, S, E); }
        else { pg8::EpiResid<true> E{(pg8::bf16_t*)(ws + WS_XB), (float*)(ws + WS_ROWSQ), P.out}; pg8::gemm_phase<pg8::EpiResid<true>, pg8::StaticOrder, true, true>(F.lds, g, S, E); } } break;
    }
}

__global__ void __launch_bounds__(NTHR, 2) hgpm_fwd(Params P) {
    extern __shared__ __attribute__((aligned(16))) unsigned char lds_raw[];
    Frame F; F.lds = (LAS unsigned char*)lds_raw; F.tid = threadIdx.x; F.lane = F.tid & 63; F.wave = __builtin_amdgcn_readfirstlane(F.tid >> 6);
    F.G = gridDim.x; { const int bx = blockIdx.x; F.vb = (F.G % 8 == 0) ? (bx % 8) * (F.G / 8) + bx / 8 : bx; }
#if USE_CG_SYNC
    cg::grid_group grid = cg::this_grid();
#define GRID_SYNC() grid.sync()
#else
    volatile LAS unsigned* misc = (volatile LAS unsigned*)(F.lds + MISC_OFF);
    if (F.tid < 64) misc[F.tid] = 0u;
    __syncthreads();
    const XcdBarrier bar = xcd_barrier_post((unsigned*)(P.ws + WS_CTL) + 1024, misc + 8);
#define GRID_SYNC() xcd_barrier(bar)
#endif
    for (int ph = P.ph_lo; ph < P.ph_hi; ++ph) {
        run_phase(F, P, ph);
#ifdef DUPK
#ifndef DUPSUB
#define DUPSUB 0
#endif
        if (ph % PH_PER_LAYER == DUPK && ph != N_PHASES - 1 && (DUPK != 6 || ph < PH_PER_LAYER)) { GRID_SYNC(); run_phase(F, P, ph, DUPSUB); }
        if (DUPK == 23 && ph % PH_PER_LAYER == 3) { GRID_SYNC(); run_phase(F, P, ph - 1, 0); GRID_SYNC(); run_phase(F, P, ph, 0); }
#endif
        if (ph + 1 < P.ph_hi) GRID_SYNC();
    }
}

#ifndef N_LAUNCH_MODE
#define N_LAUNCH_MODE 0
#endif
extern "C" void kernel_launch(void* const* d_in, const int* in_sizes, int n_in, void* d_out, int out_size, void* d_ws, size_t ws_size, hipStream_t stream) {
    static int grid = 0;
    if (grid == 0) {
        if (n_in != 19 || in_sizes[0] != TT * DM || out_size != TT * DM || ws_size < WS_END) { fprintf(stderr, "kernel_launch: unexpected shapes (n_in %d, in0 %d, out %d, ws %zu)\n", n_in, n_in > 0 ? in_sizes[0] : -1, out_size, ws_size); grid = -1; return; }
        int dev = 0, cus = 0, per_cu = 0;
        if (hipGetDevice(&dev) != hipSuccess || hipDeviceGetAttribute(&cus, hipDeviceAttributeMultiprocessorCount, dev) != hipSuccess) { grid = -1; return; }
        if (hipFuncSetAttribute((const void*)hgpm_fwd, hipFuncAttributeMaxDynamicSharedMemorySize, LDS_BYTES) != hipSuccess) { fprintf(stderr, "kernel_launch: hipFuncSetAttribute failed\n"); grid = -1; return; }
        if (hipOccupancyMaxActiveBlocksPerMultiprocessor(&per_cu, (const void*)hgpm_fwd, NTHR, LDS_BYTES) != hipSuccess || per_cu < 1) { fprintf(stderr, "kernel_launch: occupancy query says %d blocks per CU\n", per_cu); per_cu = 1; }
        (void)hipGetLastError();
        grid = cus;
    }
    if (grid < 0) return;
    Params p{};
    p.x = (const float*)d_in[0]; p.pos = (const int*)d_in[1]; p.attn_norm = (const float*)d_in[2]; p.w_in = (const float*)d_in[3]; p.sgu_ln_g = (const float*)d_in[4]; p.sgu_ln_b = (const float*)d_in[5];
    p.sgu_w = (const float*)d_in[6]; p.sgu_b = (const float*)d_in[7]; p.sinks = (const float*)d_in[8]; p.conv_w = (const float*)d_in[9]; p.a_log = (const float*)d_in[10]; p.dt_bias = (const float*)d_in[11];
    p.dn_norm = (const float*)d_in[12]; p.w_branch = (const float*)d_in[13]; p.w_out = (const float*)d_in[14]; p.ffn_norm = (const float*)d_in[15]; p.w_gate_up = (const float*)d_in[16]; p.w_down = (const float*)d_in[17];
    p.final_norm = (const float*)d_in[18]; p.out = (float*)d_out; p.ws = (unsigned char*)d_ws;
#if N_LAUNCH_MODE == 0
    p.ph_lo = 0; p.ph_hi = N_PHASES;
#if USE_CG_SYNC
    void* args[] = {&p};
    hipError_t e = hipLaunchCooperativeKernel((const void*)hgpm_fwd, dim3(grid), dim3(NTHR), args, LDS_BYTES, stream);
    if (e != hipSuccess) fprintf(stderr, "kernel_launch: cooperative launch failed: %s (grid %d)\n", hipGetErrorString(e), grid);
#else
    if (hipMemsetAsync((char*)d_ws + WS_CTL, 0, CTL_ZERO_BYTES, stream) != hipSuccess) { fprintf(stderr, "kernel_launch: hipMemsetAsync failed\n"); return; }
    hipLaunchKernelGGL(hgpm_fwd, dim3(grid), dim3(NTHR), LDS_BYTES, stream, p);
#endif
#else
    for (int ph = 0; ph < N_PHASES; ++ph) { p.ph_lo = ph; p.ph_hi = ph + 1; hipLaunchKernelGGL(hgpm_fwd, dim3(grid), dim3(NTHR), LDS_BYTES, stream, p); }
#endif
}
```

Before: 2.245 ms.

## Process DeltaNet chunk tasks in pairs per block with blocked fp32 MFMA triangular inverse

The DeltaNet pre-chunk phase now runs two chunk/head tasks per block, each handled by four waves in its own half of LDS. The cumulative gate scan moves into registers via wave shuffles, each thread computes the causal conv for two adjacent rows, and the decayed-q output is written straight from registers. The serial single-wave triangular solve for T is replaced by a blocked 16x16 inverse built from fp32 MFMA. The weight-pad and SGU-mask loops become fixed-size single-shot writes that assume a particular grid size, and blockIdx/grid values are pinned in scalar registers.

```diff
diff --git a/kernel.hip b/kernel.hip
--- a/kernel.hip
+++ b/kernel.hip
@@ -374,12 +374,12 @@
         if (r < 3 * I_BR) { const int n = r / I_BR; transpose_item<0>(P.w_branch + ((size_t)l * 3 + n) * 512 * 1024, 1024, 0, 512, 1024, nullptr, (bf16*)(P.ws + WS_WBR) + (size_t)n * 1024 * 512, scr, r % I_BR, F.lane); continue; } r -= 3 * I_BR;
         transpose_item<0>(P.w_out + (size_t)l * DM * DM, DM, 0, DM, DM, nullptr, (bf16*)(P.ws + WS_WOUT), scr, r, F.lane);
     }
-    const int gt = F.vb * NTHR + F.tid, NGT = F.G * NTHR;
     bf16* wpad = (bf16*)(P.ws + WS_WIN) + (size_t)NMIX * DM;
-    for (int i = gt; i < 8 * DM; i += NGT) { const int c = i >> 10, k = i & 1023; wpad[i] = (bf16)(pk2(win[(size_t)k * INC + C_BETA + c] * an[k], 0.f) & 0xffffu); }
-    for (int i = gt; i < 248 * DM / 8; i += NGT) ((u32x4*)(wpad + 8 * DM))[i] = (u32x4){0u, 0u, 0u, 0u};
-    bf16* sw = (bf16*)(P.ws + WS_SGUW); const float* sgw = P.sgu_w + (size_t)l * 4 * 128 * 128;
-    for (int i = gt; i < 4 * 128 * 128 / 2; i += NGT) { const int e = 2 * i, s = e & 127, t = (e >> 7) & 127; const float a = s <= t ? sgw[e] : 0.f, b = (s + 1) <= t ? sgw[e + 1] : 0.f; ((unsigned*)sw)[i] = pk2(a, b); }
+    const int gi = F.vb * NTHR + F.tid;
+    if (F.vb < 16) { const int c = gi >> 10, k = gi & 1023; wpad[gi] = (bf16)(pk2(win[(size_t)k * INC + C_BETA + c] * an[k], 0.f) & 0xffffu); }
+    if (F.vb < 62) { unsigned zz = 0u; asm volatile("" : "+v"(zz)); ((u32x4*)(wpad + 8 * DM))[gi] = (u32x4){zz, zz, zz, zz}; }
+    if (F.vb < 64) { bf16* sw = (bf16*)(P.ws + WS_SGUW); const float* sgw = P.sgu_w + (size_t)l * 4 * 128 * 128;
+        const int e = 2 * gi, sx = e & 127, t = (e >> 7) & 127; const float a = sx <= t ? sgw[e] : 0.f, bq = (sx + 1) <= t ? sgw[e + 1] : 0.f; ((unsigned*)sw)[gi] = pk2(a, bq); }
 }
 __device__ __forceinline__ void p0_ffn_weights(const Frame& F, const Params& P, int l) {
     LAS float* scr = (LAS float*)(F.lds + F.wave * TR_SCR);
@@ -515,114 +515,160 @@
     __syncthreads();
 }
 
-__device__ __forceinline__ void dn_pre_task(const Frame& F, const Params& P, int l, int task) {
+#define MFMA16F(a, b, c) __builtin_amdgcn_mfma_f32_16x16x4f32((a), (b), (c), 0, 0, 0)
+constexpr int DP_HALF = 81920, DP_QS = 0, DP_KS = 17408, DP_LM = 0, DP_TF = 17408, DP_KT = 34816, DP_VT = 53248, DP_TAB = 71680;
+__device__ __forceinline__ f32x4 blk_mm(const LAS float* X, const LAS float* Y, f32x4 c, int lane) {
+    const int q = lane & 15, g = lane >> 4;
+#pragma unroll
+    for (int s = 0; s < 4; ++s) c = MFMA16F(X[q * 68 + 4 * s + g], Y[(4 * s + g) * 68 + q], c);
+    return c;
+}
+__device__ __forceinline__ f32x4 blk_mm_acc(const LAS float* Z, const f32x4 p, int lane) {
+    const int q = lane & 15, g = lane >> 4; f32x4 c = {0.f, 0.f, 0.f, 0.f};
+#pragma unroll
+    for (int s = 0; s < 4; ++s) c = MFMA16F(Z[q * 68 + 4 * g + s], p[s], c);
+    return c;
+}
+__device__ __forceinline__ void blk_store_neg(LAS float* T, const f32x4 qv, int lane) {
+    const int q = lane & 15, g = lane >> 4;
+#pragma unroll
+    for (int r = 0; r < 4; ++r) T[(4 * g + r) * 68 + q] = -qv[r];
+}
+__device__ __forceinline__ void dn_pre_pair(const Frame& F, const Params& P, int l, int pair) {
+    const int half = F.wave >> 2, hw = F.wave & 3, ht = F.tid & 255, task = pair * 2 + half;
     const int hd = task & 3, cbn = task >> 2, b = cbn >> 7, n = cbn & 127, m0 = cbn * 64;
     const bf16* qkvc = (const bf16*)(P.ws + WS_QKVC); const float* ba = (const float*)(P.ws + WS_BA);
     unsigned char* outb = P.ws + WS_DN + (size_t)task * DN_TASK_BYTES;
-    LAS bf16* qs = (LAS bf16*)F.lds;
-    LAS bf16* ks = (LAS bf16*)(F.lds + 17408);
-    LAS bf16* kT = (LAS bf16*)(F.lds + 34816);
-    LAS bf16* vT = (LAS bf16*)(F.lds + 53248);
-    LAS float* Lm = (LAS float*)(F.lds + 71680);
-    LAS bf16* Tm = (LAS bf16*)(F.lds + 89088);
-    LAS float* tg = (LAS float*)(F.lds + 98304);
-    LAS float *tgc = tg + 64, *tbeta = tg + 128, *teg = tg + 192, *ted = tg + 256, *tsb = tg + 320;
+    LAS unsigned char* L0 = F.lds + half * DP_HALF;
+    LAS bf16* qs = (LAS bf16*)(L0 + DP_QS);
+    LAS bf16* ks = (LAS bf16*)(L0 + DP_KS);
+    LAS float* Lm = (LAS float*)(L0 + DP_LM);
+    LAS float* Tf = (LAS float*)(L0 + DP_TF);
+    LAS bf16* kT = (LAS bf16*)(L0 + DP_KT);
+    LAS bf16* vT = (LAS bf16*)(L0 + DP_VT);
+    LAS float* tgc = (LAS float*)(L0 + DP_TAB);
+    LAS float *tbeta = tgc + 64, *ted = tgc + 128, *tsb = tgc + 192;
     const int lr = F.lane & 31, h = F.lane >> 5;
-    { const int t = F.tid >> 3, seg = F.tid & 7, c0 = seg * 16; const int row = m0 + t;
-      const float beta = fast_sigmoid(ba[(size_t)row * 8 + hd]); const float xa = ba[(size_t)row * 8 + 4 + hd] + P.dt_bias[l * 4 + hd];
-      const float sp = fmaxf(xa, 0.f) + __logf(1.0f + __expf(-fabsf(xa))); const float gt = -__expf(P.a_log[l * 4 + hd]) * sp;
-      if (seg == 0) { tg[t] = gt; tbeta[t] = beta; }
-#pragma unroll
-      for (int part = 0; part < 3; ++part) { const int col0 = part * 512 + hd * 128 + c0; float acc[16];
-#pragma unroll
-          for (int i = 0; i < 16; ++i) acc[i] = 0.f;
-#pragma unroll
-          for (int tap = 0; tap < 4; ++tap) { const int sr = n * 64 + t - 3 + tap; if (sr >= 0) {
-              const bf16* src = qkvc + (size_t)(b * SEQ + sr) * 1536 + col0; const u32x4 w1 = *(const u32x4*)src, w2 = *(const u32x4*)(src + 8);
+    float beta_l, gc_l, gl;
+    { const int row = m0 + F.lane; beta_l = fast_sigmoid(ba[(size_t)row * 8 + hd]); const float xa = ba[(size_t)row * 8 + 4 + hd] + P.dt_bias[l * 4 + hd];
+      const float sp = fmaxf(xa, 0.f) + __logf(1.0f + __expf(-fabsf(xa))); float x = -__expf(P.a_log[l * 4 + hd]) * sp;
+#pragma unroll
+      for (int o = 1; o < 64; o <<= 1) { const float y = __shfl_up(x, o); if (F.lane >= o) x += y; }
+      gc_l = x; gl = __shfl(x, 63);
+      if (hw == 0) { tgc[F.lane] = x; tbeta[F.lane] = beta_l; ted[F.lane] = __expf(gl - x); tsb[F.lane] = beta_l * __expf(x); if (F.lane == 0) ((float*)(P.ws + WS_CD))[task] = __expf(gl); } }
+    { const int seg = ht & 7, tq = ht >> 3, t0 = 2 * tq, c0 = seg * 16;
+      const float be0 = __shfl(beta_l, t0), be1 = __shfl(beta_l, t0 + 1), eg0 = __expf(__shfl(gc_l, t0)), eg1 = __expf(__shfl(gc_l, t0 + 1));
+#pragma unroll
+      for (int part = 0; part < 3; ++part) { const int col0 = part * 512 + hd * 128 + c0;
+          float a0[16], a1[16];
+#pragma unroll
+          for (int i = 0; i < 16; ++i) { a0[i] = 0.f; a1[i] = 0.f; }
+          const f32x4* cw = (const f32x4*)(P.conv_w + (size_t)l * 4 * 1536 + col0);
+#pragma unroll
+          for (int j = 0; j < 5; ++j) { const int sr = n * 64 + t0 - 3 + j;
+              u32x4 w1 = {0u, 0u, 0u, 0u}, w2 = {0u, 0u, 0u, 0u};
+              if (sr >= 0) { const bf16* src = qkvc + (size_t)(b * SEQ + sr) * 1536 + col0; w1 = *(const u32x4*)src; w2 = *(const u32x4*)(src + 8); }
               const float xv[16] = {bflo(w1.x), bfhi(w1.x), bflo(w1.y), bfhi(w1.y), bflo(w1.z), bfhi(w1.z), bflo(w1.w), bfhi(w1.w), bflo(w2.x), bfhi(w2.x), bflo(w2.y), bfhi(w2.y), bflo(w2.z), bfhi(w2.z), bflo(w2.w), bfhi(w2.w)};
-              const f32x4* cw = (const f32x4*)(P.conv_w + ((size_t)l * 4 + tap) * 1536 + col0);
-#pragma unroll
-              for (int q = 0; q < 4; ++q) { const f32x4 w = cw[q]; acc[4 * q] += xv[4 * q] * w.x; acc[4 * q + 1] += xv[4 * q + 1] * w.y; acc[4 * q + 2] += xv[4 * q + 2] * w.z; acc[4 * q + 3] += xv[4 * q + 3] * w.w; } } }
-          float ss = 0.f;
-#pragma unroll
-          for (int i = 0; i < 16; ++i) { acc[i] = acc[i] * fast_sigmoid(acc[i]); ss += acc[i] * acc[i]; }
-          if (part < 2) { ss += __shfl_xor(ss, 1); ss += __shfl_xor(ss, 2); ss += __shfl_xor(ss, 4); const float rn = __builtin_amdgcn_rsqf(ss + NORM_EPS) * (part == 0 ? 0.08838834764831845f : 1.0f);
-#pragma unroll
-              for (int i = 0; i < 16; ++i) acc[i] *= rn; }
+#pragma unroll
+              for (int q = 0; q < 4; ++q) {
+                  if (j < 4) { const f32x4 w = cw[j * 384 + q];
+#pragma unroll
+                      for (int e = 0; e < 4; ++e) a0[4 * q + e] += xv[4 * q + e] * w[e]; }
+                  if (j >= 1) { const f32x4 w = cw[(j - 1) * 384 + q];
+#pragma unroll
+                      for (int e = 0; e < 4; ++e) a1[4 * q + e] += xv[4 * q + e] * w[e]; } } }
+          float s0 = 0.f, s1 = 0.f;
+#pragma unroll
+          for (int i = 0; i < 16; ++i) { a0[i] = a0[i] * fast_sigmoid(a0[i]); a1[i] = a1[i] * fast_sigmoid(a1[i]); s0 += a0[i] * a0[i]; s1 += a1[i] * a1[i]; }
+          if (part < 2) { s0 += __shfl_xor(s0, 1); s0 += __shfl_xor(s0, 2); s0 += __shfl_xor(s0, 4); s1 += __shfl_xor(s1, 1); s1 += __shfl_xor(s1, 2); s1 += __shfl_xor(s1, 4);
+              const float sc = part == 0 ? 0.08838834764831845f : 1.0f, r0 = __builtin_amdgcn_rsqf(s0 + NORM_EPS) * sc, r1 = __builtin_amdgcn_rsqf(s1 + NORM_EPS) * sc;
+#pragma unroll
+              for (int i = 0; i < 16; ++i) { a0[i] *= r0; a1[i] *= r1; } }
           else {
 #pragma unroll
-              for (int i = 0; i < 16; ++i) acc[i] *= beta; }
-          unsigned pk[8];
-#pragma unroll
-          for (int i = 0; i < 8; ++i) pk[i] = pk2(acc[2 * i], acc[2 * i + 1]);
-          if (part < 2) { LAS bf16* dst = (part == 0 ? qs : ks) + t * 136 + c0; *(LAS u32x4*)dst = (u32x4){pk[0], pk[1], pk[2], pk[3]}; *(LAS u32x4*)(dst + 8) = (u32x4){pk[4], pk[5], pk[6], pk[7]}; }
-          if (part >= 1) { LAS bf16* dT = part == 1 ? kT : vT;
-#pragma unroll
-              for (int i = 0; i < 8; ++i) { dT[(c0 + 2 * i) * 72 + t] = (bf16)(pk[i] & 0xffffu); dT[(c0 + 2 * i + 1) * 72 + t] = (bf16)(pk[i] >> 16); } }
+              for (int i = 0; i < 16; ++i) { a0[i] *= be0; a1[i] *= be1; } }
+          if (part < 2) { LAS bf16* d0 = (part == 0 ? qs : ks) + t0 * 136 + c0;
+              *(LAS u32x4*)d0 = (u32x4){pk2(a0[0], a0[1]), pk2(a0[2], a0[3]), pk2(a0[4], a0[5]), pk2(a0[6], a0[7])}; *(LAS u32x4*)(d0 + 8) = (u32x4){pk2(a0[8], a0[9]), pk2(a0[10], a0[11]), pk2(a0[12], a0[13]), pk2(a0[14], a0[15])};
+              *(LAS u32x4*)(d0 + 136) = (u32x4){pk2(a1[0], a1[1]), pk2(a1[2], a1[3]), pk2(a1[4], a1[5]), pk2(a1[6], a1[7])}; *(LAS u32x4*)(d0 + 144) = (u32x4){pk2(a1[8], a1[9]), pk2(a1[10], a1[11]), pk2(a1[12], a1[13]), pk2(a1[14], a1[15])}; }
+          if (part == 0) {
+#pragma unroll
+              for (int rr = 0; rr < 2; ++rr) { const float* a = rr ? a1 : a0; const float e = rr ? eg1 : eg0; const int t = t0 + rr;
+#pragma unroll
+                  for (int hh = 0; hh < 2; ++hh) { u32x4 o; o.x = pk2(a[4 * hh] * e, a[4 * hh + 1] * e); o.y = pk2(a[4 * hh + 2] * e, a[4 * hh + 3] * e); o.z = pk2(a[8 + 4 * hh] * e, a[9 + 4 * hh] * e); o.w = pk2(a[10 + 4 * hh] * e, a[11 + 4 * hh] * e);
+                      *(u32x4*)(outb + DN_OFF_QD + (((t >> 5) * 8 + seg) * 64 + (t & 31) + 32 * hh) * 16) = o; } } }
+          else { LAS bf16* dT = part == 1 ? kT : vT;
+#pragma unroll
+              for (int i = 0; i < 16; ++i) *(LAS unsigned*)(dT + (c0 + i) * 72 + t0) = pk2(a0[i], a1[i]); }
       }
     }
     __syncthreads();
-    if (F.wave == 0) { float x = tg[F.lane];
-#pragma unroll
-        for (int o = 1; o < 64; o <<= 1) { const float y = __shfl_up(x, o); if (F.lane >= o) x += y; }
-        const float gl = __shfl(x, 63); tgc[F.lane] = x; const float e = __expf(x); teg[F.lane] = e; ted[F.lane] = __expf(gl - x); tsb[F.lane] = tbeta[F.lane] * e;
-        if (F.lane == 0) ((float*)(P.ws + WS_CD))[task] = __expf(gl); }
-    __syncthreads();
-    if (F.wave < 4) { const int it = F.wave >> 1, jt = F.wave & 1; f32x16 acc = zero16();
-        if (jt <= it) {
-#pragma unroll
-            for (int s = 0; s < 8; ++s) { const bf16x8 a = *(const LAS bf16x8*)(ks + (32 * it + lr) * 136 + 16 * s + 8 * h), bb = *(const LAS bf16x8*)(ks + (32 * jt + lr) * 136 + 16 * s + 8 * h); acc = MFMA32(a, bb, acc); } }
-        const int j = 32 * jt + lr; const float gj = tgc[j];
-#pragma unroll
-        for (int rg = 0; rg < 16; ++rg) { const int i = 32 * it + crow(rg, h); const float v = i > j ? tbeta[i] * acc[rg] * __expf(tgc[i] - gj) : 0.f; Lm[i * 68 + j] = v; } }
-    else { const int w4 = F.wave - 4, jt = w4 >> 1, ct = w4 & 1; f32x16 acc = zero16();
-        if (jt <= ct) {
-#pragma unroll
-            for (int s = 0; s < 8; ++s) { const bf16x8 a = *(const LAS bf16x8*)(ks + (32 * jt + lr) * 136 + 16 * s + 8 * h), bb = *(const LAS bf16x8*)(qs + (32 * ct + lr) * 136 + 16 * s + 8 * h); acc = MFMA32(a, bb, acc); } }
-        const int c = 32 * ct + lr; const float gcc = tgc[c];
-#pragma unroll
-        for (int rg = 0; rg < 16; ++rg) { const int jp = 32 * jt + crow(rg, h); acc[rg] = jp <= c ? acc[rg] * __expf(gcc - tgc[jp]) : 0.f; }
-#pragma unroll
-        for (int s = 0; s < 2; ++s) *(bf16x8*)(outb + DN_OFF_AT + ((ct * 4 + 2 * jt + s) * 64 + F.lane) * 16) = pack_step(acc, s); }
-    __syncthreads();
-    if (F.wave == 0) { LAS float* Tf = (LAS float*)(F.lds + 99840);
-#pragma unroll 1
-        for (int bi = 0; bi < 4; ++bi) { float rr[16];
-#pragma unroll
-            for (int ii = 0; ii < 16; ++ii) rr[ii] = (F.lane == 16 * bi + ii) ? 1.f : 0.f;
-#pragma unroll 1
-            for (int j = 0; j < 16 * bi; j += 4) { const float t0 = Tf[j * 64 + F.lane], t1 = Tf[(j + 1) * 64 + F.lane], t2 = Tf[(j + 2) * 64 + F.lane], t3 = Tf[(j + 3) * 64 + F.lane];
-#pragma unroll
-                for (int ii = 0; ii < 16; ++ii) { const f32x4 lv = *(const LAS f32x4*)(Lm + (16 * bi + ii) * 68 + j); rr[ii] -= (lv.x * t0 + lv.y * t1) + (lv.z * t2 + lv.w * t3); } }
-#pragma unroll
-            for (int ii = 0; ii < 16; ++ii) {
-#pragma unroll
-                for (int j4 = 0; j4 < ii; j4 += 4) { const f32x4 lv = *(const LAS f32x4*)(Lm + (16 * bi + ii) * 68 + 16 * bi + j4);
-                    rr[ii] -= lv.x * rr[j4]; if (j4 + 1 < ii) rr[ii] -= lv.y * rr[j4 + 1]; if (j4 + 2 < ii) rr[ii] -= lv.z * rr[j4 + 2]; if (j4 + 3 < ii) rr[ii] -= lv.w * rr[j4 + 3]; }
-                Tf[(16 * bi + ii) * 64 + F.lane] = rr[ii]; Tm[(16 * bi + ii) * 72 + F.lane] = (bf16)(pk2(rr[ii], 0.f) & 0xffffu); } } }
-    else { for (int f = F.wave - 1; f < 32; f += 7) {
-            if (f < 16) { const int mt = f >> 3, s = f & 7, c = 32 * mt + lr; const float e = teg[c];
-                const u32x2 lo = *(const LAS u32x2*)(qs + c * 136 + 16 * s + 4 * h), hi = *(const LAS u32x2*)(qs + c * 136 + 16 * s + 8 + 4 * h);
-                u32x4 o; o.x = pk2(bflo(lo.x) * e, bfhi(lo.x) * e); o.y = pk2(bflo(lo.y) * e, bfhi(lo.y) * e); o.z = pk2(bflo(hi.x) * e, bfhi(hi.x) * e); o.w = pk2(bflo(hi.y) * e, bfhi(hi.y) * e);
-                *(u32x4*)(outb + DN_OFF_QD + ((mt * 8 + s) * 64 + F.lane) * 16) = o; }
-            else { const int f2 = f - 16, dt = f2 >> 2, s = f2 & 3, d = 32 * dt + lr;
-                const u32x2 lo = *(const LAS u32x2*)(kT + d * 72 + 16 * s + 4 * h), hi = *(const LAS u32x2*)(kT + d * 72 + 16 * s + 8 + 4 * h);
-                const f32x4 e0 = *(const LAS f32x4*)(ted + 16 * s + 4 * h), e1 = *(const LAS f32x4*)(ted + 16 * s + 8 + 4 * h);
-                u32x4 o; o.x = pk2(bflo(lo.x) * e0.x, bfhi(lo.x) * e0.y); o.y = pk2(bflo(lo.y) * e0.z, bfhi(lo.y) * e0.w); o.z = pk2(bflo(hi.x) * e1.x, bfhi(hi.x) * e1.y); o.w = pk2(bflo(hi.y) * e1.z, bfhi(hi.y) * e1.w);
-                *(u32x4*)(outb + DN_OFF_KD + ((dt * 4 + s) * 64 + F.lane) * 16) = o; } } }
-    __syncthreads();
-    { const int it = F.wave >> 2, et = F.wave & 3; f32x16 acc = zero16();
-#pragma unroll
-      for (int s = 0; s < 4; ++s) { const bf16x8 a = *(const LAS bf16x8*)(Tm + (32 * it + lr) * 72 + 16 * s + 8 * h), bb = *(const LAS bf16x8*)(vT + (32 * et + lr) * 72 + 16 * s + 8 * h); acc = MFMA32(a, bb, acc); }
-      u32x4 o0, o1; o0.x = pk2(acc[0], acc[1]); o0.y = pk2(acc[2], acc[3]); o0.z = pk2(acc[4], acc[5]); o0.w = pk2(acc[6], acc[7]); o1.x = pk2(acc[8], acc[9]); o1.y = pk2(acc[10], acc[11]); o1.z = pk2(acc[12], acc[13]); o1.w = pk2(acc[14], acc[15]);
-      unsigned char* up = outb + DN_OFF_U + ((et * 2 + it) * 64 + F.lane) * 32; *(u32x4*)up = o0; *(u32x4*)(up + 16) = o1; }
-    { const int dt = F.wave >> 1, it = F.wave & 1; f32x16 acc = zero16();
-#pragma unroll
-      for (int s = 0; s < 4; ++s) { const u32x4 kw = *(const LAS u32x4*)(kT + (32 * dt + lr) * 72 + 16 * s + 8 * h); const f32x4 e0 = *(const LAS f32x4*)(tsb + 16 * s + 8 * h), e1 = *(const LAS f32x4*)(tsb + 16 * s + 8 * h + 4);
-          u32x4 aw; aw.x = pk2(bflo(kw.x) * e0.x, bfhi(kw.x) * e0.y); aw.y = pk2(bflo(kw.y) * e0.z, bfhi(kw.y) * e0.w); aw.z = pk2(bflo(kw.z) * e1.x, bfhi(kw.z) * e1.y); aw.w = pk2(bflo(kw.w) * e1.z, bfhi(kw.w) * e1.w);
-          const bf16x8 bb = *(const LAS bf16x8*)(Tm + (32 * it + lr) * 72 + 16 * s + 8 * h); acc = MFMA32(__builtin_bit_cast(bf16x8, aw), bb, acc); }
-#pragma unroll
-      for (int s = 0; s < 2; ++s) *(bf16x8*)(outb + DN_OFF_W + ((it * 8 + 2 * dt + s) * 64 + F.lane) * 16) = pack_step(acc, s); }
+    f32x16 accG = zero16(), accA = zero16(); const int i2 = hw >> 1, j2 = hw & 1;
+    if (j2 <= i2) {
+#pragma unroll
+        for (int s = 0; s < 8; ++s) { const bf16x8 a = *(const LAS bf16x8*)(ks + (32 * i2 + lr) * 136 + 16 * s + 8 * h), bb = *(const LAS bf16x8*)(ks + (32 * j2 + lr) * 136 + 16 * s + 8 * h); accG = MFMA32(a, bb, accG); } }
+    if (i2 <= j2) {
+#pragma unroll
+        for (int s = 0; s < 8; ++s) { const bf16x8 a = *(const LAS bf16x8*)(ks + (32 * i2 + lr) * 136 + 16 * s + 8 * h), bb = *(const LAS bf16x8*)(qs + (32 * j2 + lr) * 136 + 16 * s + 8 * h); accA = MFMA32(a, bb, accA); } }
+    __syncthreads();
+    { const int j = 32 * j2 + lr; const float gj = tgc[j];
+#pragma unroll
+      for (int rg = 0; rg < 16; ++rg) { const int i = 32 * i2 + crow(rg, h); Lm[i * 68 + j] = i > j ? tbeta[i] * accG[rg] * __expf(tgc[i] - gj) : 0.f; }
+      const int c = 32 * j2 + lr; const float gcc = tgc[c];
+#pragma unroll
+      for (int rg = 0; rg < 16; ++rg) { const int jp = 32 * i2 + crow(rg, h); accA[rg] = jp <= c ? accA[rg] * __expf(gcc - tgc[jp]) : 0.f; }
+#pragma unroll
+      for (int s = 0; s < 2; ++s) *(bf16x8*)(outb + DN_OFF_AT + ((j2 * 4 + 2 * i2 + s) * 64 + F.lane) * 16) = pack_step(accA, s); }
+    __syncthreads();
+    { const LAS float* Ld = Lm + (16 * hw) * 68 + 16 * hw; LAS float* Td = Tf + (16 * hw) * 68 + 16 * hw; const int c = F.lane & 15; float t[16];
+#pragma unroll
+      for (int ii = 0; ii < 16; ++ii) { float a = (ii == c) ? 1.f : 0.f;
+#pragma unroll
+          for (int j4 = 0; j4 < ii; j4 += 4) { const f32x4 lv = *(const LAS f32x4*)(Ld + ii * 68 + j4); a -= lv.x * t[j4]; if (j4 + 1 < ii) a -= lv.y * t[j4 + 1]; if (j4 + 2 < ii) a -= lv.z * t[j4 + 2]; if (j4 + 3 < ii) a -= lv.w * t[j4 + 3]; }
+          t[ii] = a; }
+      if (F.lane < 16) {
+#pragma unroll
+          for (int ii = 0; ii < 16; ++ii) Td[ii * 68 + c] = t[ii]; }
+      else {
+          const int zc = F.lane - 16;
+#pragma unroll
+          for (int ii = 0; ii < 16; ++ii) { const int col = 16 * hw + 16 + zc; if (col < 64) Tf[(16 * hw + ii) * 68 + col] = 0.f; } } }
+    __syncthreads();
+    if (hw < 3) { const int i = hw + 1, j = hw; f32x4 p = {0.f, 0.f, 0.f, 0.f};
+        p = blk_mm(Lm + (16 * i) * 68 + 16 * j, Tf + (16 * j) * 68 + 16 * j, p, F.lane);
+        blk_store_neg(Tf + (16 * i) * 68 + 16 * j, blk_mm_acc(Tf + (16 * i) * 68 + 16 * i, p, F.lane), F.lane); }
+    __syncthreads();
+    if (hw < 2) { const int i = hw + 2, j = hw; f32x4 p = {0.f, 0.f, 0.f, 0.f};
+        p = blk_mm(Lm + (16 * i) * 68 + 16 * j, Tf + (16 * j) * 68 + 16 * j, p, F.lane);
+        p = blk_mm(Lm + (16 * i) * 68 + 16 * (j + 1), Tf + (16 * (j + 1)) * 68 + 16 * j, p, F.lane);
+        blk_store_neg(Tf + (16 * i) * 68 + 16 * j, blk_mm_acc(Tf + (16 * i) * 68 + 16 * i, p, F.lane), F.lane); }
+    __syncthreads();
+    if (hw == 0) { f32x4 p = {0.f, 0.f, 0.f, 0.f};
+        p = blk_mm(Lm + 48 * 68, Tf, p, F.lane); p = blk_mm(Lm + 48 * 68 + 16, Tf + 16 * 68, p, F.lane); p = blk_mm(Lm + 48 * 68 + 32, Tf + 32 * 68, p, F.lane);
+        blk_store_neg(Tf + 48 * 68, blk_mm_acc(Tf + 48 * 68 + 48, p, F.lane), F.lane); }
+    __syncthreads();
+#define DP_TFRAG(row_, s_) ({ const LAS f32x4* tp_ = (const LAS f32x4*)(Tf + (row_) * 68 + 16 * (s_) + 8 * h); const f32x4 x0_ = tp_[0], x1_ = tp_[1]; \
+        u32x4 tw_; tw_.x = pk2(x0_.x, x0_.y); tw_.y = pk2(x0_.z, x0_.w); tw_.z = pk2(x1_.x, x1_.y); tw_.w = pk2(x1_.z, x1_.w); __builtin_bit_cast(bf16x8, tw_); })
+#pragma unroll
+    for (int it = 0; it < 2; ++it) { const int et = hw; f32x16 acc = zero16();
+#pragma unroll
+        for (int s = 0; s < 4; ++s) { const bf16x8 a = DP_TFRAG(32 * it + lr, s), bb = *(const LAS bf16x8*)(vT + (32 * et + lr) * 72 + 16 * s + 8 * h); acc = MFMA32(a, bb, acc); }
+        u32x4 o0, o1; o0.x = pk2(acc[0], acc[1]); o0.y = pk2(acc[2], acc[3]); o0.z = pk2(acc[4], acc[5]); o0.w = pk2(acc[6], acc[7]); o1.x = pk2(acc[8], acc[9]); o1.y = pk2(acc[10], acc[11]); o1.z = pk2(acc[12], acc[13]); o1.w = pk2(acc[14], acc[15]);
+        unsigned char* up = outb + DN_OFF_U + ((et * 2 + it) * 64 + F.lane) * 32; *(u32x4*)up = o0; *(u32x4*)(up + 16) = o1; }
+#pragma unroll
+    for (int it = 0; it < 2; ++it) { const int dt = hw; f32x16 acc = zero16();
+#pragma unroll
+        for (int s = 0; s < 4; ++s) { const u32x4 kw = *(const LAS u32x4*)(kT + (32 * dt + lr) * 72 + 16 * s + 8 * h); const f32x4 e0 = *(const LAS f32x4*)(tsb + 16 * s + 8 * h), e1 = *(const LAS f32x4*)(tsb + 16 * s + 8 * h + 4);
+            u32x4 aw; aw.x = pk2(bflo(kw.x) * e0.x, bfhi(kw.x) * e0.y); aw.y = pk2(bflo(kw.y) * e0.z, bfhi(kw.y) * e0.w); aw.z = pk2(bflo(kw.z) * e1.x, bfhi(kw.z) * e1.y); aw.w = pk2(bflo(kw.w) * e1.z, bfhi(kw.w) * e1.w);
+            const bf16x8 bb = DP_TFRAG(32 * it + lr, s); acc = MFMA32(__builtin_bit_cast(bf16x8, aw), bb, acc); }
+#pragma unroll
+        for (int s = 0; s < 2; ++s) *(bf16x8*)(outb + DN_OFF_W + ((it * 8 + 2 * dt + s) * 64 + F.lane) * 16) = pack_step(acc, s); }
+#undef DP_TFRAG
+#pragma unroll
+    for (int s = 0; s < 4; ++s) { const int dt = hw, d = 32 * dt + lr;
+        const u32x2 lo = *(const LAS u32x2*)(kT + d * 72 + 16 * s + 4 * h), hi = *(const LAS u32x2*)(kT + d * 72 + 16 * s + 8 + 4 * h);
+        const f32x4 e0 = *(const LAS f32x4*)(ted + 16 * s + 4 * h), e1 = *(const LAS f32x4*)(ted + 16 * s + 8 + 4 * h);
+        u32x4 o; o.x = pk2(bflo(lo.x) * e0.x, bfhi(lo.x) * e0.y); o.y = pk2(bflo(lo.y) * e0.z, bfhi(lo.y) * e0.w); o.z = pk2(bflo(hi.x) * e1.x, bfhi(hi.x) * e1.y); o.w = pk2(bflo(hi.y) * e1.z, bfhi(hi.y) * e1.w);
+        *(u32x4*)(outb + DN_OFF_KD + ((dt * 4 + s) * 64 + F.lane) * 16) = o; }
     __syncthreads();
 }
 constexpr int SC_BUF = 49152;
@@ -809,7 +855,7 @@
 
 constexpr int PH_PER_LAYER = 9, N_PHASES = DEPTH * PH_PER_LAYER + 1;
 __device__ __forceinline__ void run_phase(const Frame& F0, const Params& P0, int ph, int sub = 0) {
-    Frame F = F0; Params P = P0; asm volatile("" : "+v"(F.tid)); F.lane = F.tid & 63; F.wave = __builtin_amdgcn_readfirstlane(F.tid >> 6);
+    Frame F = F0; Params P = P0; asm volatile("" : "+v"(F.tid)); F.lane = F.tid & 63; F.wave = __builtin_amdgcn_readfirstlane(F.tid >> 6); asm volatile("" : "+s"(F.G), "+s"(F.vb)); int bid = (int)blockIdx.x; asm volatile("" : "+s"(bid));
     { size_t zoff = 0; asm volatile("" : "+s"(zoff)); P.ws = P0.ws + zoff; }
     const int l = ph / PH_PER_LAYER, k = ph % PH_PER_LAYER;
     unsigned char* ws = P.ws; const float* rowsq = (const float*)(ws + WS_ROWSQ); const LAS float* lrs = (const LAS float*)(F.lds + pg8::LRS_OFF);
@@ -820,30 +866,30 @@
     switch (k) {
     case 0: p0_attn_weights(F, P, l); if (l == 0) p0_input(F, P); break;
     case 1: {
-        pg8::Gemm g{(const pg8::bf16_t*)(ws + WS_XB), (const pg8::bf16_t*)(ws + WS_WIN), TT, NMIXP, DM}; pg8::StaticOrder S; S.init(TT, NMIXP, F.G, (int)blockIdx.x);
+        pg8::Gemm g{(const pg8::bf16_t*)(ws + WS_XB), (const pg8::bf16_t*)(ws + WS_WIN), TT, NMIXP, DM}; pg8::StaticOrder S; S.init(TT, NMIXP, F.G, bid);
         pg8::EpiProj E{(pg8::bf16_t*)(ws + WS_UV), (pg8::bf16_t*)(ws + WS_QKVB), (pg8::bf16_t*)(ws + WS_QKVC), (pg8::bf16_t*)(ws + WS_Z), lrs, (float*)(ws + WS_BA)};
         pg8::prep_rstd(F.lds, S, rowsq);
         pg8::gemm_phase<pg8::EpiProj, pg8::StaticOrder, true, true>(F.lds, g, S, E); } break;
-    case 2: for (int t = F.vb; t < 1024; t += F.G) dn_pre_task(F, P, l, t); break;
-    case 3: { const int sb = (int)blockIdx.x; if (sb < 8) { if (!(sub & 2)) dn_scan(F, P, sb, (sub & 16) != 0); }
+    case 2: for (int t = F.vb; t < 512; t += F.G) dn_pre_pair(F, P, l, t); break;
+    case 3: { const int sb = bid; if (sb < 8) { if (!(sub & 2)) dn_scan(F, P, sb, (sub & 16) != 0); }
               else if (!(sub & 1)) { const int nb = F.G - 8; for (int t = sb - 8; t < 768; t += nb) { if (t < 256) { if (!(sub & 4)) swa_task(F, P, l, t); } else if (!(sub & 8)) sgu_task(F, P, l, t - 256); } } } break;
     case 4: for (int t = F.vb; t < 1024; t += F.G) dn_out_task(F, P, l, t); p0_ffn_weights(F, P, l); break;
     case 5: {
 #pragma unroll 1
         for (int n = 0; n < 3; ++n) {
-            { pg8::Gemm g{(const pg8::bf16_t*)(ws + WS_XB), (const pg8::bf16_t*)(ws + WS_WG) + (size_t)n * 1024 * 1024, TT, DM, DM}; pg8::StaticOrder S; S.init(TT, DM, F.G, (int)blockIdx.x);
+            { pg8::Gemm g{(const pg8::bf16_t*)(ws + WS_XB), (const pg8::bf16_t*)(ws + WS_WG) + (size_t)n * 1024 * 1024, TT, DM, DM}; pg8::StaticOrder S; S.init(TT, DM, F.G, bid);
               pg8::EpiSig E{(pg8::bf16_t*)(ws + WS_UV), lrs}; if (n == 0) pg8::prep_rstd(F.lds, S, rowsq); pg8::gemm_phase<pg8::EpiSig, pg8::StaticOrder, true, true>(F.lds, g, S, E); }
             __syncthreads();
-            { pg8::Gemm g{(const pg8::bf16_t*)(ws + WS_BR) + (size_t)n * TT * 512, (const pg8::bf16_t*)(ws + WS_WBR) + (size_t)n * 1024 * 512, TT, DM, 512}; pg8::StaticOrder S; S.init(TT, DM, F.G, (int)blockIdx.x);
+            { pg8::Gemm g{(const pg8::bf16_t*)(ws + WS_BR) + (size_t)n * TT * 512, (const pg8::bf16_t*)(ws + WS_WBR) + (size_t)n * 1024 * 512, TT, DM, 512}; pg8::StaticOrder S; S.init(TT, DM, F.G, bid);
               if (n == 0) { pg8::EpiMerge<false> E{(const pg8::bf16_t*)(ws + WS_UV), (pg8::bf16_t*)(ws + WS_DN)}; pg8::gemm_phase<pg8::EpiMerge<false>, pg8::StaticOrder, true, true>(F.lds, g, S, E); }
               else { pg8::EpiMerge<true> E{(const pg8::bf16_t*)(ws + WS_UV), (pg8::bf16_t*)(ws + WS_DN)}; pg8::gemm_phase<pg8::EpiMerge<true>, pg8::StaticOrder, true, true>(F.lds, g, S, E); } }
             __syncthreads();
         } } break;
-    case 6: { pg8::Gemm g{(const pg8::bf16_t*)(ws + WS_DN), (const pg8::bf16_t*)(ws + WS_WOUT), TT, DM, DM}; pg8::StaticOrder S; S.init(TT, DM, F.G, (int)blockIdx.x);
+    case 6: { pg8::Gemm g{(const pg8::bf16_t*)(ws + WS_DN), (const pg8::bf16_t*)(ws + WS_WOUT), TT, DM, DM}; pg8::StaticOrder S; S.init(TT, DM, F.G, bid);
         pg8::EpiResid<false> E{(pg8::bf16_t*)(ws + WS_XB), (float*)(ws + WS_ROWSQ), nullptr}; pg8::gemm_phase<pg8::EpiResid<false>, pg8::StaticOrder, true, true>(F.lds, g, S, E); } break;
-    case 7: { pg8::Gemm g{(const pg8::bf16_t*)(ws + WS_XB), (const pg8::bf16_t*)(ws + WS_WGU), TT, 2 * DFF, DM}; pg8::StaticOrder S; S.init(TT, 2 * DFF, F.G, (int)blockIdx.x);
+    case 7: { pg8::Gemm g{(const pg8::bf16_t*)(ws + WS_XB), (const pg8::bf16_t*)(ws + WS_WGU), TT, 2 * DFF, DM}; pg8::StaticOrder S; S.init(TT, 2 * DFF, F.G, bid);
         pg8::EpiGU E{(pg8::bf16_t*)(ws + WS_HID), lrs}; pg8::prep_rstd(F.lds, S, rowsq); pg8::gemm_phase<pg8::EpiGU, pg8::StaticOrder, true, true>(F.lds, g, S, E); } break;
-    case 8: { pg8::Gemm g{(const pg8::bf16_t*)(ws + WS_HID), (const pg8::bf16_t*)(ws + WS_WDN), TT, DM, DFF}; pg8::StaticOrder S; S.init(TT, DM, F.G, (int)blockIdx.x);
+    case 8: { pg8::Gemm g{(const pg8::bf16_t*)(ws + WS_HID), (const pg8::bf16_t*)(ws + WS_WDN), TT, DM, DFF}; pg8::StaticOrder S; S.init(TT, DM, F.G, bid);
         if (l < DEPTH - 1) { pg8::EpiResid<false> E{(pg8::bf16_t*)(ws + WS_XB), (float*)(ws + WS_ROWSQ), nullptr}; pg8::gemm_phase<pg8::EpiResid<false>, pg8::StaticOrder, true, true>(F.lds, g, S, E); }
         else { pg8::EpiResid<true> E{(pg8::bf16_t*)(ws + WS_XB), (float*)(ws + WS_ROWSQ), P.out}; pg8::gemm_phase<pg8::EpiResid<true>, pg8::StaticOrder, true, true>(F.lds, g, S, E); } } break;
     }
```

Result: faster. 2.079 ms (-7.4%).
